# Performance work log

Hardware: AMD Instinct MI355X
Metric: run time of the kernel (lower is better)

Reference implementation:

```python
"""Hybrid diffusion / flow-matching backbone: DEPTH=2 consecutive trunk layers over latent tokens with a context prefix.

Inputs:
  x      (BATCH, SEQ, D_MODEL)     noisy latent tokens on a flattened grid (row = t // GRID_W, col = t % GRID_W)
  c      (BATCH, D_MODEL)          per-sample conditioning vector (timestep + pooled condition)
  ctx    (BATCH, CTX_LEN, D_MODEL) context tokens (un-noised prefix, no grid / position)
  c_ctx  (D_MODEL,)                learned constant conditioning vector for context tokens
  + per-layer parameters.
Output:
  (BATCH, SEQ, D_MODEL) latent stream after the layers.

Even layers: one combined input projection feeding two parallel head groups
  A: grouped-query attention (QK-RMSNorm, 2-D axial rotary on latent tokens, bidirectional, 128-query blocks;
     latent queries attend in one softmax to all latent keys + all context keys, context queries to context keys only)
  B: short gated convolution y = B * conv3(C * x_in) (centred depthwise width-3, context and latent as separate sequences)
  outputs concatenated into one output projection.
Odd layers: multi-scale pooling mixer (windows 2/4/8/16 on four channel groups, centred, cumulative-sum form,
  minus identity, per-group linear map, per-channel scale).
Every layer: adaLN-modulated pre-RMSNorm sub-layers and a ConvGLU channel mixer (centred depthwise width-3 conv on
the gate branch between up-projection and SiLU).
"""
import jax, jax.numpy as jnp
from jax import lax

D_MODEL = 1024
BATCH = 2
SEQ = 8192
DEPTH = 2

GRID_W = 64
CTX_LEN = 256
HEAD_DIM = 128
N_Q_HEADS = 4
N_KV_HEADS = 2
ATTN_WIDTH = N_Q_HEADS * HEAD_DIM
KV_WIDTH = N_KV_HEADS * HEAD_DIM
CONV_WIDTH = D_MODEL - ATTN_WIDTH
SHORT_CONV_K = 3
IN_PROJ_WIDTH = ATTN_WIDTH + 2 * KV_WIDTH + 3 * CONV_WIDTH
PROJ_SPLITS = (ATTN_WIDTH,
               ATTN_WIDTH + KV_WIDTH,
               ATTN_WIDTH + 2 * KV_WIDTH,
               ATTN_WIDTH + 2 * KV_WIDTH + CONV_WIDTH,
               ATTN_WIDTH + 2 * KV_WIDTH + 2 * CONV_WIDTH)
Q_BLOCK = 128
ROPE_THETA = 10000.0
POOL_WINDOWS = (2, 4, 8, 16)
N_POOL_GROUPS = len(POOL_WINDOWS)
POOL_GROUP = D_MODEL // N_POOL_GROUPS
D_FF = 2816
FFN_CONV_K = 3
N_MOD = 6
EPS = 1e-6
N_EVEN = (DEPTH + 1) // 2
N_ODD = DEPTH // 2


def rms_norm(x, gain):
    xf = x.astype(jnp.float32)
    y = xf * lax.rsqrt(jnp.mean(xf * xf, axis=-1, keepdims=True) + EPS)
    return (y * gain.astype(jnp.float32)).astype(x.dtype)


def modulate(h, shift, scale):
    return h * (1.0 + scale) + shift


def dwconv_centred(h, w):
    """Centred depthwise conv over positions with zero padding. h (B, N, C), w (K, C), K odd."""
    k = w.shape[0]
    p = k // 2
    n = h.shape[1]
    hp = jnp.pad(h, ((0, 0), (p, p), (0, 0)))
    return sum(hp[:, j:j + n] * w[j] for j in range(k))


def axial_rope_tables(rows):
    """cos/sin of shape (rows*GRID_W, 2 axes, HEAD_DIM//4): axis 0 = row index, axis 1 = column index."""
    row_ids = jnp.repeat(jnp.arange(rows), GRID_W).astype(jnp.float32)
    col_ids = jnp.tile(jnp.arange(GRID_W), rows).astype(jnp.float32)
    axis_dim = HEAD_DIM // 2
    inv_freq = jnp.power(ROPE_THETA, -jnp.arange(0, axis_dim, 2, dtype=jnp.float32) / axis_dim)
    ang = jnp.stack([row_ids[:, None] * inv_freq, col_ids[:, None] * inv_freq], axis=1)
    return jnp.cos(ang), jnp.sin(ang)


def apply_axial_rope(x, cos, sin):
    """x (B, N, H, HEAD_DIM): first half of dims rotated by row angle, second half by column angle."""
    b, n, h, d = x.shape
    xr = x.reshape(b, n, h, 2, 2, d // 4)
    x1, x2 = xr[..., 0, :], xr[..., 1, :]
    c = cos[None, :, None].astype(x.dtype)
    s = sin[None, :, None].astype(x.dtype)
    out = jnp.stack([x1 * c - x2 * s, x2 * c + x1 * s], axis=-2)
    return out.reshape(b, n, h, d)


def gqa_softmax(qg, k, v):
    """qg (B, Q, KVH, G, hd); k, v (B, T, KVH, hd) -> (B, Q, KVH, G, hd)."""
    scores = jnp.einsum('bqkgd,btkd->bkgqt', qg, k).astype(jnp.float32) * (HEAD_DIM ** -0.5)
    p = jax.nn.softmax(scores, axis=-1).astype(v.dtype)
    return jnp.einsum('bkgqt,btkd->bqkgd', p, v)


def latent_attention(q, k_lat, v_lat, k_ctx, v_ctx):
    """Bidirectional latent queries over all latent keys + all context keys, swept in 128-query blocks."""
    b, n, hq, hd = q.shape
    g = hq // N_KV_HEADS
    k_all = jnp.concatenate([k_ctx, k_lat], axis=1)
    v_all = jnp.concatenate([v_ctx, v_lat], axis=1)
    nblk = n // Q_BLOCK
    qb = q.reshape(b, nblk, Q_BLOCK, N_KV_HEADS, g, hd).transpose(1, 0, 2, 3, 4, 5)
    out = lax.map(lambda qblk: gqa_softmax(qblk, k_all, v_all), qb)
    return out.transpose(1, 0, 2, 3, 4, 5).reshape(b, n, hq * hd)


def context_attention(q, k, v):
    b, n, hq, hd = q.shape
    qg = q.reshape(b, n, N_KV_HEADS, hq // N_KV_HEADS, hd)
    return gqa_softmax(qg, k, v).reshape(b, n, hq * hd)


def split_projection(p, q_gain, k_gain):
    b, n, _ = p.shape
    q, k, v, gate_b, gate_c, x_in = jnp.split(p, PROJ_SPLITS, axis=-1)
    q = rms_norm(q.reshape(b, n, N_Q_HEADS, HEAD_DIM), q_gain)
    k = rms_norm(k.reshape(b, n, N_KV_HEADS, HEAD_DIM), k_gain)
    v = v.reshape(b, n, N_KV_HEADS, HEAD_DIM)
    return q, k, v, gate_b, gate_c, x_in


def even_mixer(a_lat, a_ctx, cos, sin, w_in, q_gain, k_gain, conv_w, w_out, with_ctx_out):
    """Parallel head groups: GQA attention (A) and short gated conv (B), one input / one output projection."""
    b, lc, _ = a_ctx.shape
    if with_ctx_out:
        cq, ck, cv, cgb, cgc, cxin = split_projection(a_ctx @ w_in, q_gain, k_gain)
    else:
        ckv = a_ctx @ w_in[:, ATTN_WIDTH:ATTN_WIDTH + 2 * KV_WIDTH]
        ck, cv = jnp.split(ckv, 2, axis=-1)
        ck = rms_norm(ck.reshape(b, lc, N_KV_HEADS, HEAD_DIM), k_gain)
        cv = cv.reshape(b, lc, N_KV_HEADS, HEAD_DIM)
    q, k, v, gate_b, gate_c, x_in = split_projection(a_lat @ w_in, q_gain, k_gain)
    q = apply_axial_rope(q, cos, sin)
    k = apply_axial_rope(k, cos, sin)
    attn = latent_attention(q, k, v, ck, cv)
    conv = gate_b * dwconv_centred(gate_c * x_in, conv_w)
    y_lat = jnp.concatenate([attn, conv], axis=-1) @ w_out
    y_ctx = None
    if with_ctx_out:
        c_attn = context_attention(cq, ck, cv)
        c_conv = cgb * dwconv_centred(cgc * cxin, conv_w)
        y_ctx = jnp.concatenate([c_attn, c_conv], axis=-1) @ w_out
    return y_lat, y_ctx


def pool_mixer(h, pool_w, pool_scale):
    """Multi-scale centred mean pooling minus identity per channel group, per-group linear map, per-channel scale.
    h (B, N, D); pool_w (G, D/G, D/G); pool_scale (D,)."""
    b, n, d = h.shape
    hf = h.astype(jnp.float32)
    cs = jnp.pad(jnp.cumsum(hf, axis=1), ((0, 0), (1, 0), (0, 0)))
    t = jnp.arange(n)
    groups = []
    for gi, w in enumerate(POOL_WINDOWS):
        lo = jnp.clip(t - w // 2, 0, n)
        hi = jnp.clip(t + w - w // 2, 0, n)
        sl = slice(gi * POOL_GROUP, (gi + 1) * POOL_GROUP)
        csg = cs[:, :, sl]
        mean = (csg[:, hi] - csg[:, lo]) / (hi - lo).astype(jnp.float32)[None, :, None]
        groups.append(mean - hf[:, :, sl])
    pooled = jnp.stack(groups, axis=2).astype(h.dtype)
    mixed = jnp.einsum('bngc,gce->bnge', pooled, pool_w).reshape(b, n, d)
    return mixed * pool_scale


def conv_glu(h, w_up, conv_w, conv_b, w_down):
    """Gated MLP with centred depthwise conv on the gate branch before SiLU."""
    gate, val = jnp.split(h @ w_up, 2, axis=-1)
    gate = dwconv_centred(gate, conv_w) + conv_b
    return (jax.nn.silu(gate) * val) @ w_down


def setup_inputs(seed: int = 0) -> dict:
    key = jax.random.key(seed)
    ks = jax.random.split(key, 24)
    f32 = jnp.float32
    nrm = lambda k, shape, s: jax.random.normal(k, shape, f32) * s
    d = D_MODEL
    return {
        "x": nrm(ks[0], (BATCH, SEQ, d), 1.0),
        "c": nrm(ks[1], (BATCH, d), 1.0),
        "ctx": nrm(ks[2], (BATCH, CTX_LEN, d), 1.0),
        "c_ctx": nrm(ks[3], (d,), 1.0),
        "ada_w": nrm(ks[4], (DEPTH, d, N_MOD * d), 0.5 * d ** -0.5),
        "ada_b": nrm(ks[5], (DEPTH, N_MOD * d), 0.02),
        "mix_norm": 1.0 + nrm(ks[6], (DEPTH, d), 0.02),
        "ffn_norm": 1.0 + nrm(ks[7], (DEPTH, d), 0.02),
        "even_w_in": nrm(ks[8], (N_EVEN, d, IN_PROJ_WIDTH), d ** -0.5),
        "even_q_gain": 1.0 + nrm(ks[9], (N_EVEN, HEAD_DIM), 0.02),
        "even_k_gain": 1.0 + nrm(ks[10], (N_EVEN, HEAD_DIM), 0.02),
        "even_conv_w": nrm(ks[11], (N_EVEN, SHORT_CONV_K, CONV_WIDTH), SHORT_CONV_K ** -0.5),
        "even_w_out": nrm(ks[12], (N_EVEN, ATTN_WIDTH + CONV_WIDTH, d), (ATTN_WIDTH + CONV_WIDTH) ** -0.5),
        "odd_pool_w": nrm(ks[13], (N_ODD, N_POOL_GROUPS, POOL_GROUP, POOL_GROUP), POOL_GROUP ** -0.5),
        "odd_pool_scale": 1.0 + nrm(ks[14], (N_ODD, d), 0.02),
        "ffn_w_up": nrm(ks[15], (DEPTH, d, 2 * D_FF), d ** -0.5),
        "ffn_conv_w": nrm(ks[16], (DEPTH, FFN_CONV_K, D_FF), FFN_CONV_K ** -0.5),
        "ffn_conv_b": nrm(ks[17], (DEPTH, D_FF), 0.02),
        "ffn_w_down": nrm(ks[18], (DEPTH, D_FF, d), D_FF ** -0.5),
    }


def reference(x, c, ctx, c_ctx, ada_w, ada_b, mix_norm, ffn_norm, even_w_in, even_q_gain, even_k_gain,
              even_conv_w, even_w_out, odd_pool_w, odd_pool_scale, ffn_w_up, ffn_conv_w, ffn_conv_b, ffn_w_down):
    b, n, d = x.shape
    rows = n // GRID_W
    cos, sin = axial_rope_tables(rows)
    silu_c = jax.nn.silu(c)
    silu_cc = jax.nn.silu(c_ctx)
    h_ctx = ctx
    for l in range(DEPTH):
        ctx_later = any(j % 2 == 0 for j in range(l + 1, DEPTH))
        need_ctx = (l % 2 == 0) or ctx_later
        mod_lat = (silu_c @ ada_w[l] + ada_b[l])[:, None, :]
        sh1, sc1, g1, sh2, sc2, g2 = jnp.split(mod_lat, N_MOD, axis=-1)
        a_lat = modulate(rms_norm(x, mix_norm[l]), sh1, sc1)
        if need_ctx:
            mod_ctx = (silu_cc @ ada_w[l] + ada_b[l])[None, None, :]
            csh1, csc1, cg1, csh2, csc2, cg2 = jnp.split(mod_ctx, N_MOD, axis=-1)
            a_ctx = modulate(rms_norm(h_ctx, mix_norm[l]), csh1, csc1)
        if l % 2 == 0:
            e = l // 2
            y_lat, y_ctx = even_mixer(a_lat, a_ctx, cos, sin, even_w_in[e], even_q_gain[e], even_k_gain[e],
                                      even_conv_w[e], even_w_out[e], ctx_later)
        else:
            o = l // 2
            y_lat = pool_mixer(a_lat, odd_pool_w[o], odd_pool_scale[o])
            y_ctx = pool_mixer(a_ctx, odd_pool_w[o], odd_pool_scale[o]) if ctx_later else None
        x = x + g1 * y_lat
        f_lat = modulate(rms_norm(x, ffn_norm[l]), sh2, sc2)
        x = x + g2 * conv_glu(f_lat, ffn_w_up[l], ffn_conv_w[l], ffn_conv_b[l], ffn_w_down[l])
        if ctx_later:
            h_ctx = h_ctx + cg1 * y_ctx
            f_ctx = modulate(rms_norm(h_ctx, ffn_norm[l]), csh2, csc2)
            h_ctx = h_ctx + cg2 * conv_glu(f_ctx, ffn_w_up[l], ffn_conv_w[l], ffn_conv_b[l], ffn_w_down[l])
    return x
```

## Files before the change

kernel.hip:

```cpp
#include <hip/hip_runtime.h>
#include <hip/hip_bf16.h>
#include <cstdio>
#include <cstdint>
#include <type_traits>

#ifndef MK_N_LAUNCHES
#define MK_N_LAUNCHES 1
#endif

#ifndef DBG_MAXPH
#define DBG_MAXPH 13
#ifndef PROBE_FLAGS
#define PROBE_FLAGS 0
#endif
#endif
#define LAS __attribute__((address_space(3)))
#define GAS __attribute__((address_space(1)))
typedef unsigned short bf16_t;
typedef short bf16x8 __attribute__((ext_vector_type(8)));
typedef float f32x4 __attribute__((ext_vector_type(4)));
typedef float f32x2 __attribute__((ext_vector_type(2)));
typedef unsigned u32x4 __attribute__((ext_vector_type(4)));
typedef unsigned u32x2 __attribute__((ext_vector_type(2)));
typedef __bf16 bf16x2_t __attribute__((ext_vector_type(2)));

constexpr int DM = 1024, SEQ = 8192, NB = 2, MROWS = NB * SEQ, CTXL = 256, MCTX = NB * CTXL, MALL = MROWS + MCTX;
constexpr int NIN = 2560, DFF = 2816, NUP = 2 * DFF, SKV = CTXL + SEQ;
constexpr int NMOD = 6 * DM;
constexpr float EPS = 1e-6f;
constexpr int NTHREADS = 512, NWAVES = 8;

constexpr size_t al256(size_t x) { return (x + 255) & ~(size_t)255; }
constexpr size_t WS_CTL = 0, CTL_BYTES = 1u << 20;
constexpr size_t WS_MODF = CTL_BYTES;
constexpr size_t WS_TAB = WS_MODF + al256((size_t)2 * 3 * NMOD * 4);
constexpr size_t WS_BIN = WS_TAB + al256((size_t)192 * 32 * 8);
constexpr size_t WS_BUP = WS_BIN + al256((size_t)3 * NIN * 4);
constexpr size_t WS_GP = WS_BUP + al256((size_t)4 * NUP * 4);
constexpr size_t WS_RSTD0 = WS_GP + al256(256 * 4);
constexpr size_t WS_SSQ = WS_RSTD0 + al256((size_t)MALL * 4);
constexpr size_t SSQ_BYTES = al256((size_t)MROWS * 16 * 4);
constexpr size_t WS_HALO = WS_SSQ + 3 * SSQ_BYTES;
constexpr size_t WS_WIN = WS_HALO + al256((size_t)64 * 22 * 6 * 128 * 4);
constexpr size_t WS_WOUT = WS_WIN + al256((size_t)3 * NIN * DM * 2);
constexpr size_t WS_WPOOL = WS_WOUT + al256((size_t)DM * DM * 2);
constexpr size_t WS_WUP = WS_WPOOL + al256((size_t)4 * 256 * 256 * 2);
constexpr size_t WS_WDN = WS_WUP + al256((size_t)4 * NUP * DM * 2);
constexpr size_t WS_XB = WS_WDN + al256((size_t)2 * DM * DFF * 2);
constexpr size_t WS_R2 = WS_XB + al256((size_t)MALL * DM * 2);
constexpr size_t WS_Q = WS_R2;
constexpr size_t WS_KA = WS_Q + al256((size_t)MROWS * 512 * 2);
constexpr size_t WS_VA = WS_KA + al256((size_t)NB * SKV * 256 * 2);
constexpr size_t WS_BU = WS_VA + al256((size_t)NB * SKV * 256 * 2);
constexpr size_t WS_CC = WS_BU + al256((size_t)MROWS * DM * 2);
constexpr size_t WS_END = WS_CC + al256((size_t)MROWS * DM * 2);
constexpr size_t WS_H = WS_R2;
constexpr size_t WS_PL = WS_R2;
static_assert(WS_H + (size_t)MROWS * DFF * 2 <= WS_END, "H overlay");
constexpr size_t WS_XE = WS_END;
constexpr size_t WS_TOP = WS_XE + (size_t)64 * 4 * 16 * 256 * 4;
static_assert(WS_TOP <= (size_t)256 * 1024 * 1024, "workspace");

constexpr int RING_BYTES = 131072;
constexpr int XCH_OFF = RING_BYTES;
constexpr int MISC_OFF = XCH_OFF + 16384;
constexpr int LDS_BYTES = MISC_OFF + 256;

__device__ __forceinline__ unsigned cvtpk(float lo, float hi) { f32x2 v = {lo, hi}; bf16x2_t b = __builtin_convertvector(v, bf16x2_t); return __builtin_bit_cast(unsigned, b); }
__device__ __forceinline__ void st16_wt(void* p, u32x4 w) { asm volatile("global_store_dwordx4 %0, %1, off sc1\n\ts_nop 1" :: "v"(p), "v"(w) : "memory"); }
__device__ __forceinline__ void st8_wt(void* p, u32x2 w) { asm volatile("global_store_dwordx2 %0, %1, off sc1\n\ts_nop 1" :: "v"(p), "v"(w) : "memory"); }
__device__ __forceinline__ float bflo(unsigned w) { return __uint_as_float(w << 16); }
__device__ __forceinline__ float bfhi(unsigned w) { return __uint_as_float(w & 0xffff0000u); }
__device__ __forceinline__ float silu_f(float x) { return x * __builtin_amdgcn_rcpf(1.0f + __builtin_amdgcn_exp2f(-1.4426950408889634f * x)); }
__device__ __forceinline__ float wave_sum(float v) {
#pragma unroll
    for (int o = 1; o < 64; o <<= 1) v += __shfl_xor(v, o);
    return v;
}
#define LDS_WAIT() asm volatile("s_waitcnt lgkmcnt(0)" ::: "memory")
#define VM_WAIT() asm volatile("s_waitcnt vmcnt(0)" ::: "memory")
#define RLX_AGENT __ATOMIC_RELAXED, __HIP_MEMORY_SCOPE_AGENT

__device__ __forceinline__ int map_in(int o) {
    if (o < 768) { const int base = o & ~127, d = o & 127, a = d >> 6, hf = (d >> 5) & 1, i = d & 31; return base + 2 * (a * 32 + i) + hf; }
    if (o < 1536) return o;
    const int s = (o >= 2048) ? 1 : 0, ch = o - (s ? 2048 : 1536); return 1536 + 256 * (ch >> 7) + 128 * s + (ch & 127);
}
__device__ __forceinline__ int map_up(int o) { const int s = (o >= DFF) ? 1 : 0, ch = o - s * DFF; return 256 * (ch >> 7) + 128 * s + (ch & 127); }

struct Args {
    const float *x, *c, *ctx, *c_ctx, *ada_w, *ada_b, *mix_norm, *ffn_norm, *w_in, *q_gain, *k_gain, *conv_w, *w_out, *pool_w, *pool_scale, *w_up, *fconv_w, *fconv_b, *w_down;
    float* out; unsigned char* ws; int ph_lo, ph_hi, grid, pad;
    int prog[16];
};
typedef const Args __attribute__((address_space(4))) KArgs;

namespace pg8 {
constexpr int BM = 256, BK = 64, HALF = 128, HTB = HALF * BK * 2, NXCD = 8, WGM = 8;
__host__ __device__ __forceinline__ int lds_byte(int r, int c) { const int st = (r >> 4) * 2 + (c >> 5), rr = r & 15, cc = c & 31, ob = rr * 64 + cc * 2; return st * 1024 + (ob ^ (((ob >> 9) & 1) << 5)); }
__host__ __device__ __forceinline__ void stage_rc(int b, int& R, int& C) { const int st = b / 1024, sb = b % 1024, swz = sb ^ (((sb >> 9) & 1) << 5); R = (st >> 1) * 16 + swz / 64; C = (st & 1) * 32 + (swz % 64) / 2; }
__host__ __device__ __forceinline__ int perm32(int rho) { const int n = rho >> 4, i = rho & 15; return 8 * (i >> 2) + 4 * n + (i & 3); }

struct Unit { int pm, pn; };
struct Gemm { const bf16_t* A; int lda; int acol; const bf16_t* Bt; int ldb; int K; size_t bbatch; };

struct StaticOrder {
    int nM, nN, nwg, G, c;
    __device__ void init(int M, int N, int G_, int c_) { nM = M / BM; nN = N / BM; nwg = nM * nN; G = G_; c = c_; }
    __device__ __forceinline__ void tile(int L, Unit& u) const {
        int wgid = L; { const int q = nwg / NXCD, r = nwg % NXCD, xcd = wgid % NXCD, off = wgid / NXCD; wgid = (xcd < r ? xcd * (q + 1) : r * (q + 1) + (xcd - r) * q) + off; }
        const int nig = WGM * nN, gid = wgid / nig, fm = gid * WGM, gsz = (nM - fm) < WGM ? (nM - fm) : WGM;
        u.pm = fm + ((wgid % nig) % gsz); u.pn = (wgid % nig) / gsz;
    }
    __device__ __forceinline__ bool next(int i, Unit& u) const { const long L = (long)i * G + c; if (L >= nwg) return false; tile((int)L, u); return true; }
};
struct InProjOrder {
    StaticOrder so;
    __device__ void init(int G_, int c_) { so.init(MROWS, NIN, G_, c_); }
    __device__ __forceinline__ bool next(int i, Unit& u) const {
        const long L = (long)i * so.G + so.c; if (L >= so.nwg + 4) return false;
        if (L < so.nwg) { so.tile((int)L, u); return true; }
        const int k = (int)L - so.nwg; u.pm = 64 + (k >> 1); u.pn = 2 + (k & 1); return true;
    }
};

template <class Epi, class Sched>
__device__ __forceinline__ void gemm_phase(LAS unsigned char* lds, LAS unsigned char* xlds, const Gemm g, const Sched& S, const Epi& E, const int tid, const int pmode = 0) {
    const int wid = __builtin_amdgcn_readfirstlane(tid >> 6), lane = tid & 63, wr = wid >> 2, wc = wid & 3, fr = lane & 15, fq = lane >> 4;
    const int K = g.K, nt = K / BK;
    unsigned voffA, voffB;
    { int R, C; stage_rc(tid * 16, R, C); const int Rb = Epi::PERM ? ((R & ~31) + perm32(R & 31)) : R;
      voffA = (unsigned)(R * g.lda + C) * 2u; voffB = (unsigned)(Rb * g.ldb + C) * 2u; }
    const size_t p2A = (size_t)64 * g.lda * 2, p2B = (size_t)64 * g.ldb * 2;
    const size_t kstep = (size_t)(BK * 2);
    const size_t hstepA = (size_t)HALF * g.lda * 2, hstepB = (size_t)HALF * g.ldb * 2;
    const unsigned ldsw = (unsigned)wid * 1024u;
    int aoff = lds_byte(wr * 64 + fr, fq * 8), boff = lds_byte(wc * 32 + fr, fq * 8) + 4 * HTB; asm volatile("" : "+v"(aoff), "+v"(boff));
#define PG8_SA(b, h) (((b) * 2 + (h)) * HTB)
#define PG8_SB(b, h) ((4 + (b) * 2 + (h)) * HTB)
#define PG8_STAGE_(bufoff, gbase, vo, p2) do { if (!(pmode & 2)) _Pragma("unroll") for (int _i = 0; _i < 2; ++_i) \
        __builtin_amdgcn_global_load_lds((const unsigned*)((const char*)(gbase) + (size_t)_i * (p2) + (vo)), (LAS unsigned*)(lds + (bufoff) + ldsw + _i * 8192), 16, 0, 0); } while (0)
#define PG8_STAGE(bufoff, gbase, which) PG8_STAGE_##which(bufoff, gbase)
#define PG8_STAGE_offA(bufoff, gbase) PG8_STAGE_(bufoff, gbase, voffA, p2A)
#define PG8_STAGE_offB(bufoff, gbase) PG8_STAGE_(bufoff, gbase, voffB, p2B)
#define PG8_LDA(dst, b, h) do { _Pragma("unroll") for (int m = 0; m < 4; ++m) _Pragma("unroll") for (int k = 0; k < 2; ++k) dst[m][k] = *(const LAS bf16x8*)(lds + aoff + (PG8_SA(b, h) + m * 2048 + k * 1024)); } while (0)
#define PG8_LDB(dst, b, h) do { _Pragma("unroll") for (int n = 0; n < 2; ++n) _Pragma("unroll") for (int k = 0; k < 2; ++k) dst[n][k] = *(const LAS bf16x8*)(lds + boff + (((b) * 2 + (h)) * HTB + n * 2048 + k * 1024)); } while (0)
#define PG8_MMA(ai, bj, At, Bt) do { __builtin_amdgcn_s_setprio(1); if (!(pmode & 1)) _Pragma("unroll") for (int m = 0; m < 4; ++m) _Pragma("unroll") for (int n = 0; n < 2; ++n) _Pragma("unroll") for (int k = 0; k < 2; ++k) \
        acc[ai][bj][m][n] = __builtin_amdgcn_mfma_f32_16x16x32_bf16(Bt[n][k], At[m][k], acc[ai][bj][m][n], 0, 0, 0); __builtin_amdgcn_s_setprio(0); } while (0)
#define PG8_WAIT_V(n) asm volatile("s_waitcnt vmcnt(" #n ")" ::: "memory")
#define PG8_WAIT_L(n) asm volatile("s_waitcnt lgkmcnt(" #n ")" ::: "memory")
#define PG8_BAR __builtin_amdgcn_s_barrier()
#define PG8_SCHED __builtin_amdgcn_sched_barrier(0)
#define PG8_UA(u) ((const char*)g.A + ((size_t)(u).pm * BM * g.lda + (size_t)(u).pn * g.acol) * 2)
#define PG8_UB(u) ((const char*)g.Bt + (size_t)(u).pn * BM * g.ldb * 2 + (size_t)((u).pm >= 64 ? 2 : ((u).pm >= 32 ? 1 : 0)) * g.bbatch)
    Unit cur, nxt; int ui = 0;
    if (!S.next(0, cur)) return;
    f32x4 acc[2][2][4][2];
#pragma unroll
    for (int a = 0; a < 2; ++a)
#pragma unroll
        for (int b = 0; b < 2; ++b)
#pragma unroll
            for (int m = 0; m < 4; ++m)
#pragma unroll
                for (int n = 0; n < 2; ++n) acc[a][b][m][n] = (f32x4){0.f, 0.f, 0.f, 0.f};
    bf16x8 At[4][2], B0[2][2], B1[2][2];
    const char* cA = PG8_UA(cur); const char* cB = PG8_UB(cur);
    PG8_STAGE(PG8_SB(0, 0), cB, offB); PG8_STAGE(PG8_SB(0, 1), cB + hstepB, offB); PG8_STAGE(PG8_SA(0, 0), cA, offA); PG8_STAGE(PG8_SA(0, 1), cA + hstepA, offA);
    if (wr == 1) PG8_BAR;
    PG8_WAIT_V(2); PG8_BAR;
    PG8_STAGE(PG8_SB(1, 0), cB + kstep, offB); PG8_STAGE(PG8_SA(1, 0), cA + kstep, offA); PG8_STAGE(PG8_SB(1, 1), cB + hstepB + kstep, offB);
    PG8_WAIT_V(6); PG8_BAR;
    for (;;) {
        const bool has_next = S.next(ui + 1, nxt);
        const char* nA = has_next ? PG8_UA(nxt) : cA; const char* nB = has_next ? PG8_UB(nxt) : cB;
        for (int t = 0; t < nt; t += 2) {
            const bool last = (t == nt - 2);
            const char* a1 = cA + (size_t)(t + 1) * kstep;
            const char* a2 = last ? nA : cA + (size_t)(t + 2) * kstep; const char* b2 = last ? nB : cB + (size_t)(t + 2) * kstep;
            const char* a3 = a2 + kstep; const char* b3 = b2 + kstep;
            PG8_LDB(B0, 0, 0); PG8_LDB(B1, 0, 1); PG8_SCHED; PG8_LDA(At, 0, 0); PG8_STAGE(PG8_SA(1, 1), a1 + hstepA, offA);
            PG8_WAIT_V(8); PG8_WAIT_L(0); PG8_BAR; PG8_MMA(0, 0, At, B0); PG8_MMA(0, 1, At, B1); PG8_BAR; PG8_SCHED;
            PG8_LDA(At, 0, 1); PG8_STAGE(PG8_SB(0, 0), b2, offB); PG8_STAGE(PG8_SB(0, 1), b2 + hstepB, offB); PG8_STAGE(PG8_SA(0, 0), a2, offA);
            PG8_WAIT_V(8); PG8_WAIT_L(0); PG8_BAR; PG8_MMA(1, 0, At, B0); PG8_MMA(1, 1, At, B1); PG8_BAR; PG8_SCHED;
            PG8_LDB(B0, 1, 0); PG8_LDB(B1, 1, 1); PG8_SCHED; PG8_LDA(At, 1, 0); PG8_STAGE(PG8_SA(0, 1), a2 + hstepA, offA);
            PG8_WAIT_V(8); PG8_WAIT_L(0); PG8_BAR; PG8_MMA(0, 0, At, B0); PG8_MMA(0, 1, At, B1); PG8_BAR; PG8_SCHED;
            PG8_LDA(At, 1, 1); PG8_STAGE(PG8_SB(1, 0), b3, offB); PG8_STAGE(PG8_SB(1, 1), b3 + hstepB, offB); PG8_STAGE(PG8_SA(1, 0), a3, offA);
            PG8_WAIT_V(8); PG8_WAIT_L(0); PG8_BAR; PG8_MMA(1, 0, At, B0); PG8_MMA(1, 1, At, B1); PG8_BAR; PG8_SCHED;
        }
        if (wr == 0) PG8_BAR;
        E(acc, cur, wr, wc, fr, fq, xlds, wid, lane);
        if (!has_next) break;
#pragma unroll
        for (int a = 0; a < 2; ++a)
#pragma unroll
            for (int b = 0; b < 2; ++b)
#pragma unroll
                for (int m = 0; m < 4; ++m)
#pragma unroll
                    for (int n = 0; n < 2; ++n) acc[a][b][m][n] = (f32x4){0.f, 0.f, 0.f, 0.f};
        cur = nxt; cA = nA; cB = nB; ++ui;
        if (wr == 1) PG8_BAR;
    }
    PG8_WAIT_V(0);
    PG8_BAR;
#undef PG8_SA
#undef PG8_SB
#undef PG8_STAGE
#undef PG8_STAGE_
#undef PG8_STAGE_offA
#undef PG8_STAGE_offB
#undef PG8_LDA
#undef PG8_LDB
#undef PG8_MMA
#undef PG8_UA
#undef PG8_UB
}
#define EPI_BAR() do { asm volatile("s_waitcnt lgkmcnt(0)" ::: "memory"); __builtin_amdgcn_s_barrier(); asm volatile("" ::: "memory"); } while (0)

struct EpiInProj {
    static constexpr bool PERM = true;
    unsigned char* wsb;
    __device__ __forceinline__ void operator()(f32x4 (&acc)[2][2][4][2], const Unit& u, int wr_, int wc_, int fr_, int fq_, LAS unsigned char* xlds, int wid, int lane) const {
        int wr = wr_, wc = wc_; asm volatile("" : "+s"(wr), "+s"(wc));
        int ln_; asm volatile("v_mbcnt_lo_u32_b32 %0, -1, 0\n\tv_mbcnt_hi_u32_b32 %0, -1, %0" : "=v"(ln_));
        const int fr = ln_ & 15, fq = ln_ >> 4; (void)fr_; (void)fq_;
        GAS unsigned char* ws = (GAS unsigned char*)wsb; asm volatile("" : "+s"(ws));
        const float* rstd0 = (const float*)(ws + WS_RSTD0); const float* bias = (const float*)(ws + WS_BIN); const float* gperm = (const float*)(ws + WS_GP); const f32x2* tab = (const f32x2*)(ws + WS_TAB);
        bf16_t* Q = (bf16_t*)(ws + WS_Q); bf16_t* KA = (bf16_t*)(ws + WS_KA); bf16_t* VA = (bf16_t*)(ws + WS_VA); bf16_t* BU = (bf16_t*)(ws + WS_BU);
        const int pm = u.pm, pn = u.pn;
        const int vec = pm < 32 ? 0 : (pm < 64 ? 1 : 2);
        const int c8 = wc * 32 + fq * 8;
        const float* bp = bias + vec * NIN + pn * 256 + c8;
        {
            f32x4 bv[2][2];
#pragma unroll
            for (int bj = 0; bj < 2; ++bj)
#pragma unroll
                for (int n = 0; n < 2; ++n) bv[bj][n] = *(const f32x4*)(bp + bj * 128 + 4 * n);
            float rs[2][4];
#pragma unroll
            for (int ai = 0; ai < 2; ++ai)
#pragma unroll
                for (int m = 0; m < 4; ++m) rs[ai][m] = rstd0[pm * 256 + ai * 128 + wr * 64 + m * 16 + fr];
#pragma unroll
            for (int ai = 0; ai < 2; ++ai) {
#pragma unroll
                for (int m = 0; m < 4; ++m)
#pragma unroll
                    for (int bj = 0; bj < 2; ++bj)
#pragma unroll
                        for (int n = 0; n < 2; ++n) acc[ai][bj][m][n] = acc[ai][bj][m][n] * rs[ai][m] + bv[bj][n];
            }
        }
        if (pn <= 2) {
            LAS float* X = (LAS float*)xlds;
#pragma unroll
            for (int ai = 0; ai < 2; ++ai)
#pragma unroll
                for (int m = 0; m < 4; ++m)
#pragma unroll
                    for (int bj = 0; bj < 2; ++bj) { const f32x4 a = acc[ai][bj][m][0], b = acc[ai][bj][m][1];
                        float s = (a[0] * a[0] + a[1] * a[1]) + (a[2] * a[2] + a[3] * a[3]) + (b[0] * b[0] + b[1] * b[1]) + (b[2] * b[2] + b[3] * b[3]);
                        s += __shfl_xor(s, 16); s += __shfl_xor(s, 32);
                        if (fq == 0) X[(ai * 128 + wr * 64 + m * 16 + fr) * 8 + bj * 4 + wc] = s; }
            EPI_BAR();
            const float* gp = gperm + (pn == 2 ? 128 : 0) + c8;
            const f32x4 g0 = *(const f32x4*)(gp), g1 = *(const f32x4*)(gp + 4);
            f32x4 cr[2][2];
#define ROPE_LOAD(g_) do { const int rt_ = ((g_) >> 2) * 128 + wr * 64 + ((g_) & 3) * 16 + fr, t_ = (pm * 256 + rt_) & (SEQ - 1); const int base_ = (wc >= 2) ? (128 * 32 + (t_ & 63) * 32) : ((t_ >> 6) * 32); \
                const f32x2* tp_ = tab + base_ + (wc & 1) * 16 + fq * 4; cr[(g_) & 1][0] = *(const f32x4*)(tp_); cr[(g_) & 1][1] = *(const f32x4*)(tp_ + 2); } while (0)
            if (pm < 64) { ROPE_LOAD(0); }
#pragma unroll
            for (int ai = 0; ai < 2; ++ai)
#pragma unroll
                for (int m = 0; m < 4; ++m) {
                    const int rt = ai * 128 + wr * 64 + m * 16 + fr, row = pm * 256 + rt;
                    f32x4 c0 = {1.f, 0.f, 1.f, 0.f}, c1 = {1.f, 0.f, 1.f, 0.f};
                    if (pm < 64) { c0 = cr[(ai * 4 + m) & 1][0]; c1 = cr[(ai * 4 + m) & 1][1]; }
                    if (pm < 64 && ai * 4 + m + 1 < 8) ROPE_LOAD(ai * 4 + m + 1);
#pragma unroll
                    for (int bj = 0; bj < 2; ++bj) {
                        const f32x4 p4 = *(const LAS f32x4*)(X + rt * 8 + bj * 4);
                        const float rn = __builtin_amdgcn_rsqf(((p4[0] + p4[1]) + (p4[2] + p4[3])) * (1.0f / 128.0f) + EPS);
                        f32x4 a = acc[ai][bj][m][0] * rn * g0, b = acc[ai][bj][m][1] * rn * g1;
                        f32x4 ra = {a[0] * c0[0] - a[1] * c0[1], a[1] * c0[0] + a[0] * c0[1], a[2] * c0[2] - a[3] * c0[3], a[3] * c0[2] + a[2] * c0[3]};
                        f32x4 rb = {b[0] * c1[0] - b[1] * c1[1], b[1] * c1[0] + b[0] * c1[1], b[2] * c1[2] - b[3] * c1[3], b[3] * c1[2] + b[2] * c1[3]};
                        u32x4 w; w.x = cvtpk(ra[0], ra[1]); w.y = cvtpk(ra[2], ra[3]); w.z = cvtpk(rb[0], rb[1]); w.w = cvtpk(rb[2], rb[3]);
                        if (pn < 2) st16_wt(Q + (size_t)row * 512 + pn * 256 + bj * 128 + c8, w);
                        else { const size_t krow = pm < 64 ? (size_t)(pm >> 5) * SKV + CTXL + (row & (SEQ - 1)) : (size_t)(pm - 64) * SKV + rt;
                            st16_wt(KA + krow * 256 + bj * 128 + c8, w); }
                    }
                    asm volatile("" ::: "memory");
                }
#undef ROPE_LOAD
        } else if (pn == 3) {
#pragma unroll
            for (int ai = 0; ai < 2; ++ai)
#pragma unroll
                for (int m = 0; m < 4; ++m) { const int rt = ai * 128 + wr * 64 + m * 16 + fr, row = pm * 256 + rt;
                    const size_t krow = pm < 64 ? (size_t)(pm >> 5) * SKV + CTXL + (row & (SEQ - 1)) : (size_t)(pm - 64) * SKV + rt;
#pragma unroll
                    for (int bj = 0; bj < 2; ++bj) { const f32x4 a = acc[ai][bj][m][0], b = acc[ai][bj][m][1];
                        u32x4 w; w.x = cvtpk(a[0], a[1]); w.y = cvtpk(a[2], a[3]); w.z = cvtpk(b[0], b[1]); w.w = cvtpk(b[2], b[3]);
                        st16_wt(VA + krow * 256 + bj * 128 + c8, w); } }
        } else if (pn <= 5) {
#pragma unroll
            for (int ai = 0; ai < 2; ++ai)
#pragma unroll
                for (int m = 0; m < 4; ++m) { const size_t row = (size_t)pm * 256 + ai * 128 + wr * 64 + m * 16 + fr;
#pragma unroll
                    for (int bj = 0; bj < 2; ++bj) { const f32x4 a = acc[ai][bj][m][0], b = acc[ai][bj][m][1];
                        u32x4 w; w.x = cvtpk(a[0], a[1]); w.y = cvtpk(a[2], a[3]); w.z = cvtpk(b[0], b[1]); w.w = cvtpk(b[2], b[3]);
                        st16_wt(BU + row * DM + (pn - 4) * 256 + bj * 128 + c8, w); } }
        } else {
#pragma unroll
            for (int ai = 0; ai < 2; ++ai)
#pragma unroll
                for (int m = 0; m < 4; ++m) { const size_t row = (size_t)pm * 256 + ai * 128 + wr * 64 + m * 16 + fr;
                    const f32x4 a = acc[ai][0][m][0] * acc[ai][1][m][0], b = acc[ai][0][m][1] * acc[ai][1][m][1];
                    u32x4 w; w.x = cvtpk(a[0], a[1]); w.y = cvtpk(a[2], a[3]); w.z = cvtpk(b[0], b[1]); w.w = cvtpk(b[2], b[3]);
                    st16_wt(BU + row * DM + 512 + (pn - 6) * 128 + c8, w); }
        }
    }
};

struct EpiResid {
    static constexpr bool PERM = false;
    unsigned char* wsb; const KArgs* kpb; int k, probe;
    template <int RIN, int OUTF>
    __device__ __forceinline__ void body(f32x4 (&acc)[2][2][4][2], const Unit& u, int wr, int wc, int fr, int fq, GAS unsigned char* ws, const KArgs* kp) const {
        float* xout = kp->out;
        const float* resid32 = nullptr; (void)resid32;
        const bf16_t* xb = (const bf16_t*)(ws + WS_XB);
        bf16_t* outb = (bf16_t*)(ws + ((probe && k != 3) ? WS_TOP : WS_XB));
        const int gate_i = k == 0 ? 2 * DM : (k == 1 ? 5 * DM : (k == 2 ? 3 * NMOD + 2 * DM : 3 * NMOD + 5 * DM));
        const float* gate = (const float*)(ws + WS_MODF) + gate_i;
        const int gstride = NMOD;
        const int has_next = (OUTF || probe) ? 0 : 1;
        float* ssq = (float*)(ws + WS_SSQ + (size_t)(k == 3 ? 0 : k) * SSQ_BYTES);
        const int pm = u.pm, pn = u.pn, b = pm >> 5;
        const int col0 = pn * 256 + wc * 32 + 4 * fq;
        float ssum[8];
#pragma unroll
        for (int gi = 0; gi < 8; ++gi) ssum[gi] = 0.f;
        f32x4 gva[2][2], gsa[2][2];
        const float* gsp = kp->pool_scale;
#pragma unroll
        for (int bj = 0; bj < 2; ++bj)
#pragma unroll
            for (int n = 0; n < 2; ++n) { const int c = col0 + bj * 128 + n * 16; gva[bj][n] = *(const f32x4*)(gate + b * gstride + c); gsa[bj][n] = *(const f32x4*)(gsp + c); }
        asm volatile("" ::: "memory");
#pragma unroll
        for (int bj = 0; bj < 2; ++bj)
#pragma unroll
            for (int n = 0; n < 2; ++n) gva[bj][n] = k == 2 ? gva[bj][n] * gsa[bj][n] : gva[bj][n];
#pragma unroll
        for (int bj = 0; bj < 2; ++bj) {
            f32x4 gv[2]; gv[0] = gva[bj][0]; gv[1] = gva[bj][1];
            typedef typename std::conditional<RIN == 0, f32x4, u32x2>::type rin_t;
            rin_t rb[4][2];
#define RES_LOAD(g_) do { int fr_o = fr; asm volatile("" : "+v"(fr_o)); const size_t rw_ = (size_t)pm * 256 + ((g_) >> 2) * 128 + wr * 64 + ((g_) & 3) * 16 + fr_o;       \
            _Pragma("unroll") for (int n = 0; n < 2; ++n) { const size_t o_ = rw_ * DM + col0 + bj * 128 + n * 16; \
                if constexpr (RIN == 0) rb[(g_) & 3][n] = *(const f32x4*)(resid32 + o_); else rb[(g_) & 3][n] = *(const u32x2*)(xb + o_); } } while (0)
            RES_LOAD(0); RES_LOAD(1); RES_LOAD(2);
#pragma unroll
            for (int gi = 0; gi < 8; ++gi) {
                const int ai = gi >> 2, m = gi & 3;
                int fr_s = fr; asm volatile("" : "+v"(fr_s));
                const size_t row = (size_t)pm * 256 + ai * 128 + wr * 64 + m * 16 + fr_s;
                if (gi + 3 < 8) RES_LOAD(gi + 3);
#pragma unroll
                for (int n = 0; n < 2; ++n) { const size_t off = row * DM + col0 + bj * 128 + n * 16;
                    f32x4 r;
                    if constexpr (RIN == 0) r = rb[gi & 3][n]; else { const u32x2 rw = rb[gi & 3][n]; r[0] = bflo(rw.x); r[1] = bfhi(rw.x); r[2] = bflo(rw.y); r[3] = bfhi(rw.y); }
                    const f32x4 o = r + gv[n] * acc[ai][bj][m][n];
                    if constexpr (OUTF) __builtin_nontemporal_store(o, (f32x4*)(xout + off));
                    else { u32x2 w_; w_.x = cvtpk(o[0], o[1]); w_.y = cvtpk(o[2], o[3]);
                        if (k == 1) *(u32x2*)(outb + off) = w_; else __builtin_nontemporal_store(w_, (u32x2*)(outb + off));
                        if (k == 1 && ((gi == 0 && wr == 0 && fr < 8) || (gi == 7 && wr == 1 && fr >= 8)))
                            *(u32x2*)((bf16_t*)(ws + WS_XE) + ((size_t)(pm * 4 + pn) * 16 + fr) * 256 + wc * 32 + 4 * fq + bj * 128 + n * 16) = w_; }
                    if (has_next) { ssum[gi] += (o[0] * o[0] + o[1] * o[1]) + (o[2] * o[2] + o[3] * o[3]); asm volatile("" : "+v"(ssum[gi])); } }
            }
#undef RES_LOAD
        }
        if (has_next) {
#pragma unroll
            for (int gi = 0; gi < 8; ++gi) { const size_t row = (size_t)pm * 256 + (gi >> 2) * 128 + wr * 64 + (gi & 3) * 16 + fr;
                float s = ssum[gi]; s += __shfl_xor(s, 16); s += __shfl_xor(s, 32); if (fq == 0) ssq[row * 16 + pn * 4 + wc] = s; }
        }
    }
    __device__ __forceinline__ void operator()(f32x4 (&acc)[2][2][4][2], const Unit& u, int wr_, int wc_, int fr_, int fq_, LAS unsigned char* xlds, int wid, int lane) const {
        int wr = wr_, wc = wc_; asm volatile("" : "+s"(wr), "+s"(wc));
        int ln_; asm volatile("v_mbcnt_lo_u32_b32 %0, -1, 0\n\tv_mbcnt_hi_u32_b32 %0, -1, %0" : "=v"(ln_));
        const int fr = ln_ & 15, fq = ln_ >> 4; (void)fr_; (void)fq_;
        GAS unsigned char* ws = (GAS unsigned char*)wsb; const KArgs* kp = kpb; asm volatile("" : "+s"(ws), "+s"(kp));
        if (k == 3) body<1, 1>(acc, u, wr, wc, fr, fq, ws, kp);
        else body<1, 0>(acc, u, wr, wc, fr, fq, ws, kp);
    }
};

__device__ __forceinline__ float dpp_f(float old, float src, int ctrl_sel) {
    const int o = __float_as_int(old), s = __float_as_int(src); int r;
    if (ctrl_sel == 0) r = __builtin_amdgcn_update_dpp(o, s, 0x111, 0xF, 0xF, false);
    else if (ctrl_sel == 1) r = __builtin_amdgcn_update_dpp(o, s, 0x101, 0xF, 0xF, false);
    else if (ctrl_sel == 2) r = __builtin_amdgcn_update_dpp(o, s, 0x121, 0xF, 0xF, false);
    else r = __builtin_amdgcn_update_dpp(o, s, 0x12F, 0xF, 0xF, false);
    return __int_as_float(r);
}
struct EpiFfnUp {
    static constexpr bool PERM = true;
    unsigned char* wsb; const KArgs* kpb; int l, cheap;
    __device__ __forceinline__ void operator()(f32x4 (&acc)[2][2][4][2], const Unit& u, int wr_, int wc_, int fr_, int fq_, LAS unsigned char* xlds, int wid, int lane) const {
        int wr = wr_, wc = wc_; asm volatile("" : "+s"(wr), "+s"(wc));
        int ln_; asm volatile("v_mbcnt_lo_u32_b32 %0, -1, 0\n\tv_mbcnt_hi_u32_b32 %0, -1, %0" : "=v"(ln_));
        const int fr = ln_ & 15, fq = ln_ >> 4; (void)fr_; (void)fq_;
        GAS unsigned char* ws = (GAS unsigned char*)wsb; const KArgs* kp = kpb; asm volatile("" : "+s"(ws), "+s"(kp));
        const float* ssq = (const float*)(ws + WS_SSQ + (size_t)(l ? 2 : 0) * SSQ_BYTES);
        const float* bias = (const float*)(ws + WS_BUP) + (size_t)l * 2 * NUP;
        const float* cw = kp->fconv_w + (size_t)l * 3 * DFF; const float* cb = kp->fconv_b + (size_t)l * DFF;
        bf16_t* H = (bf16_t*)(ws + WS_H); float* halo = (float*)(ws + WS_HALO);
        const int pm = u.pm, pn = u.pn, b = pm >> 5;
        const int c8 = wc * 32 + fq * 8, ch0 = pn * 128 + c8;
        if (cheap) {
#pragma unroll
            for (int ai = 0; ai < 2; ++ai)
#pragma unroll
                for (int m = 0; m < 4; ++m) { const size_t row = (size_t)pm * 256 + ai * 128 + wr * 64 + m * 16 + fr;
                    const f32x4 a = acc[ai][0][m][0] * acc[ai][1][m][0], c = acc[ai][0][m][1] * acc[ai][1][m][1];
                    u32x4 w; w.x = cvtpk(a[0], a[1]); w.y = cvtpk(a[2], a[3]); w.z = cvtpk(c[0], c[1]); w.w = cvtpk(c[2], c[3]);
                    *(u32x4*)(H + row * DFF + ch0) = w; }
            return;
        }
        const float* bp = bias + b * NUP + pn * 256 + c8;
        f32x4 bv[2][2], w0[2], w1[2], w2[2], cbv[2];
#pragma unroll
        for (int bj = 0; bj < 2; ++bj)
#pragma unroll
            for (int n = 0; n < 2; ++n) bv[bj][n] = *(const f32x4*)(bp + bj * 128 + 4 * n);
        LAS float* RS = (LAS float*)(xlds + 4096);
        volatile LAS int* RSPM = (volatile LAS int*)(xlds + 4096 + 1024);
        if (*RSPM != pm) {
            const int t = (wr * 4 + wc) * 64 + ln_, r = t >> 1, hf = t & 1; (void)wid; (void)lane;
            const f32x4* sp = (const f32x4*)(ssq + ((size_t)pm * 256 + r) * 16 + hf * 8); const f32x4 s0 = sp[0], s1 = sp[1];
            float tot = ((s0[0] + s0[1]) + (s0[2] + s0[3])) + ((s1[0] + s1[1]) + (s1[2] + s1[3]));
            tot += __shfl_xor(tot, 1);
            if (hf == 0) RS[r] = __builtin_amdgcn_rsqf(tot * (1.0f / DM) + EPS);
            EPI_BAR();
            if (t == 0) *RSPM = pm;
        }
#pragma unroll
        for (int ai = 0; ai < 2; ++ai)
#pragma unroll
            for (int m = 0; m < 4; ++m) { const float rs = RS[ai * 128 + wr * 64 + m * 16 + fr];
#pragma unroll
                for (int bj = 0; bj < 2; ++bj)
#pragma unroll
                    for (int n = 0; n < 2; ++n) acc[ai][bj][m][n] = acc[ai][bj][m][n] * rs + bv[bj][n]; }
        w0[0] = *(const f32x4*)(cw + ch0); w1[0] = *(const f32x4*)(cw + DFF + ch0); w2[0] = *(const f32x4*)(cw + 2 * DFF + ch0); cbv[0] = *(const f32x4*)(cb + ch0);
        LAS float* E = (LAS float*)xlds;
        if (fr == 0) {
#pragma unroll
            for (int ai = 0; ai < 2; ++ai)
#pragma unroll
                for (int n = 0; n < 2; ++n) *(LAS f32x4*)(E + ((ai * 2 + wr) * 2 + 0) * 128 + c8 + 4 * n) = acc[ai][0][0][n];
        }
        if (fr == 15) {
#pragma unroll
            for (int ai = 0; ai < 2; ++ai)
#pragma unroll
                for (int n = 0; n < 2; ++n) *(LAS f32x4*)(E + ((ai * 2 + wr) * 2 + 1) * 128 + c8 + 4 * n) = acc[ai][0][3][n];
        }
        EPI_BAR();
        w0[1] = *(const f32x4*)(cw + ch0 + 4); w1[1] = *(const f32x4*)(cw + DFF + ch0 + 4); w2[1] = *(const f32x4*)(cw + 2 * DFF + ch0 + 4); cbv[1] = *(const f32x4*)(cb + ch0 + 4);
        u32x2 hp0[4];
#pragma unroll
        for (int ai = 0; ai < 2; ++ai) {
#pragma unroll
            for (int n = 0; n < 2; ++n) {
                const int blk = ai * 2 + wr;
                const f32x4 eprev = blk > 0 ? *(const LAS f32x4*)(E + ((blk - 1) * 2 + 1) * 128 + c8 + 4 * n) : (f32x4){0.f, 0.f, 0.f, 0.f};
                const f32x4 enext = blk < 3 ? *(const LAS f32x4*)(E + ((blk + 1) * 2 + 0) * 128 + c8 + 4 * n) : (f32x4){0.f, 0.f, 0.f, 0.f};
#pragma unroll
                for (int m = 0; m < 4; ++m) {
                    const int rt = ai * 128 + wr * 64 + m * 16 + fr; const size_t row = (size_t)pm * 256 + rt;
                    f32x4 hv, pc;
#pragma unroll
                    for (int j = 0; j < 4; ++j) {
                        const float g = acc[ai][0][m][n][j];
                        float upe, dne;
                        if (m > 0) upe = dpp_f(0.f, acc[ai][0][m - 1][n][j], 2); else upe = eprev[j];
                        if (m < 3) dne = dpp_f(0.f, acc[ai][0][m + 1][n][j], 3); else dne = enext[j];
                        const float up = dpp_f(upe, g, 0), dn = dpp_f(dne, g, 1);
                        const float cv = w0[n][j] * up + w1[n][j] * g + w2[n][j] * dn + cbv[n][j];
                        pc[j] = cv; hv[j] = silu_f(cv) * acc[ai][1][m][n][j];
                    }
                    if (n == 0) { hp0[m].x = cvtpk(hv[0], hv[1]); hp0[m].y = cvtpk(hv[2], hv[3]); }
                    else { u32x4 w; w.x = hp0[m].x; w.y = hp0[m].y; w.z = cvtpk(hv[0], hv[1]); w.w = cvtpk(hv[2], hv[3]);
                        st16_wt(H + row * DFF + ch0, w); }
                    if ((m == 0 && blk == 0 && fr == 0) || (m == 3 && blk == 3 && fr == 15)) {
                        float* hp = halo + ((size_t)(pm * 22 + pn) * 6 + (m == 0 ? 0 : 3)) * 128 + c8 + 4 * n;
                        *(f32x4*)(hp) = pc; *(f32x4*)(hp + 128) = acc[ai][1][m][n]; *(f32x4*)(hp + 256) = acc[ai][0][m][n];
                    }
                }
                asm volatile("" ::: "memory");
            }
        }
    }
};
}

namespace attn {
using bf16 = __hip_bfloat16;
using s16x4 = __attribute__((ext_vector_type(4))) short;
using f32x16 = __attribute__((ext_vector_type(16))) float;
constexpr int D = 128, NW = 8, QBLK = 32, KVBLK = 64;
constexpr float SCALE = 0.088388347648318440f;
constexpr float THR = 8.f;
constexpr int LDQ = 512, LDK = 256, LDO = 1024;
constexpr size_t SHM_V = KVBLK * D * 2, SHM_K = KVBLK * D * 2, SHM_ATTN = 2 * SHM_V + 2 * SHM_K + NW * 64 * 4;
#define KSWZ(row, colB) ((row) * 256 + ((colB) ^ (((row) & 7) << 4)))
#define SBAR() __builtin_amdgcn_sched_barrier(0)
__device__ __forceinline__ int crow(int r, int hi) { return (r & 3) + 8 * (r >> 2) + 4 * hi; }
__device__ __forceinline__ unsigned cvtpk_a(float lo, float hi) { unsigned r; asm volatile("v_cvt_pk_bf16_f32 %0, %1, %2" : "=v"(r) : "v"(lo), "v"(hi)); return r; }
__device__ __forceinline__ bf16x8 ld8(const bf16* p) { return *reinterpret_cast<const bf16x8*>(p); }

__device__ __forceinline__ void partialSM(f32x16& p0, f32x16& p1, float& m_reg, float& mn, float& alpha) {
  constexpr float C = SCALE * 1.4426950408889634f;
  float pmax = p0[0]; for (int r = 1; r < 16; ++r) pmax = fmaxf(pmax, p0[r]); for (int r = 0; r < 16; ++r) pmax = fmaxf(pmax, p1[r]);
  { auto rr = __builtin_amdgcn_permlane32_swap(__float_as_uint(pmax), __float_as_uint(pmax), false, false);
    pmax = fmaxf(__uint_as_float(rr[0]), __uint_as_float(rr[1])); }
  if (__builtin_expect(__all(pmax - m_reg <= THR / SCALE), 1)) { mn = m_reg; alpha = 1.f; }
  else { mn = fmaxf(m_reg, pmax); alpha = __builtin_amdgcn_exp2f((m_reg - mn) * C); m_reg = mn; }
  float mnC = -mn * C;
  for (int r = 0; r < 16; ++r) p0[r] = fmaf(p0[r], C, mnC); for (int r = 0; r < 16; ++r) p1[r] = fmaf(p1[r], C, mnC);
  for (int r = 0; r < 16; ++r) p0[r] = __builtin_amdgcn_exp2f(p0[r]);
}
__device__ __forceinline__ void finishSM(f32x16& p0, f32x16& p1, float alpha, float& l_reg, bf16x8& pa0, bf16x8& pa1, bf16x8& pa2, bf16x8& pa3) {
  for (int r = 0; r < 16; ++r) p1[r] = __builtin_amdgcn_exp2f(p1[r]);
  float ps = 0; for (int r = 0; r < 16; ++r) ps += p0[r]; for (int r = 0; r < 16; ++r) ps += p1[r];
  { auto rr = __builtin_amdgcn_permlane32_swap(__float_as_uint(ps), __float_as_uint(ps), false, false);
    ps = __uint_as_float(rr[0]) + __uint_as_float(rr[1]); }
  l_reg = l_reg * alpha + ps;
#define PK4(P, BASE, OUT) do { unsigned a0 = cvtpk_a(P[BASE + 0], P[BASE + 1]), a1 = cvtpk_a(P[BASE + 2], P[BASE + 3]);   \
    unsigned b0 = cvtpk_a(P[BASE + 4], P[BASE + 5]), b1 = cvtpk_a(P[BASE + 6], P[BASE + 7]);                              \
    auto r0 = __builtin_amdgcn_permlane32_swap(a0, b0, false, false); auto r1 = __builtin_amdgcn_permlane32_swap(a1, b1, false, false); \
    u32x4 w = {r0[0], r1[0], r0[1], r1[1]}; OUT = *reinterpret_cast<bf16x8*>(&w); } while (0)
  PK4(p0, 0, pa0); PK4(p0, 8, pa1); PK4(p1, 0, pa2); PK4(p1, 8, pa3);
#undef PK4
}
__device__ __forceinline__ void qkt(f32x16& p0, f32x16& p1, const bf16* Ks, const bf16x8* qr, int r32, int hi) {
  p0 = f32x16{}; p1 = f32x16{};
  for (int d0 = 0; d0 < 8; ++d0) { int cb = (d0 * 16 + hi * 8) * 2;
    bf16x8 b0 = *reinterpret_cast<const bf16x8*>((const char*)Ks + KSWZ(r32, cb));
    bf16x8 b1 = *reinterpret_cast<const bf16x8*>((const char*)Ks + KSWZ(32 + r32, cb));
    p0 = __builtin_amdgcn_mfma_f32_32x32x16_bf16(b0, qr[d0], p0, 0, 0, 0);
    p1 = __builtin_amdgcn_mfma_f32_32x32x16_bf16(b1, qr[d0], p1, 0, 0, 0); }
}
__device__ __forceinline__ int v_st(int k, int c) { const int kk = (k & ~0xC) | ((k & 4) << 1) | ((k & 8) >> 1); return ((kk >> 3) * 4 + (c >> 5)) * 512 + ((kk & 7) * 32 + (c & 31)) * 2; }
__device__ __forceinline__ int v_rd_base(int lane) { return ((lane & 3) << 3) | (((lane >> 2) & 3) << 6) | (((lane >> 4) & 1) << 5) | (((lane >> 5) & 1) << 8); }
constexpr int v_rd_off(int d0, int ks, int half) { return d0 * 512 + ks * 4096 + half * 2048; }
template <int OFF> __device__ __forceinline__ s16x4 tr_read(int vb) {
  s16x4 r; asm volatile("ds_read_b64_tr_b16 %0, %1 offset:%2" : "=&v"(r) : "v"(vb), "i"(OFF) : "memory"); return r;
}
template <int D0> __device__ __forceinline__ void pv_one(f32x16& od, int vb, bf16x8 pa0, bf16x8 pa1, bf16x8 pa2, bf16x8 pa3) {
  const s16x4 l0 = tr_read<v_rd_off(D0, 0, 0)>(vb), h0 = tr_read<v_rd_off(D0, 0, 1)>(vb), l1 = tr_read<v_rd_off(D0, 1, 0)>(vb), h1 = tr_read<v_rd_off(D0, 1, 1)>(vb);
  const s16x4 l2 = tr_read<v_rd_off(D0, 2, 0)>(vb), h2 = tr_read<v_rd_off(D0, 2, 1)>(vb), l3 = tr_read<v_rd_off(D0, 3, 0)>(vb), h3 = tr_read<v_rd_off(D0, 3, 1)>(vb);
  asm volatile("s_waitcnt lgkmcnt(0)" ::: "memory"); SBAR();
#define PK(L, H) (bf16x8){L[0], L[1], L[2], L[3], H[0], H[1], H[2], H[3]}
  od = __builtin_amdgcn_mfma_f32_32x32x16_bf16(pa0, PK(l0, h0), od, 0, 0, 0);
  od = __builtin_amdgcn_mfma_f32_32x32x16_bf16(pa1, PK(l1, h1), od, 0, 0, 0);
  od = __builtin_amdgcn_mfma_f32_32x32x16_bf16(pa2, PK(l2, h2), od, 0, 0, 0);
  od = __builtin_amdgcn_mfma_f32_32x32x16_bf16(pa3, PK(l3, h3), od, 0, 0, 0);
#undef PK
}
__device__ __forceinline__ void pv_d0(f32x16* o, int vb, bf16x8 pa0, bf16x8 pa1, bf16x8 pa2, bf16x8 pa3) {
  pv_one<0>(o[0], vb, pa0, pa1, pa2, pa3); pv_one<1>(o[1], vb, pa0, pa1, pa2, pa3); pv_one<2>(o[2], vb, pa0, pa1, pa2, pa3); pv_one<3>(o[3], vb, pa0, pa1, pa2, pa3);
}

__device__ __forceinline__ void attn_dense_body(const bf16* Qb, const bf16* Kh, const bf16* Vh, bf16* Ob, int seq, char* lds, const int tid) {
  const int wid = tid >> 6, lane = tid & 63, r32 = lane & 31, hi = lane >> 5;
  bf16* V_lds = (bf16*)lds; bf16* K_lds = (bf16*)(lds + 2 * SHM_V);
  float* ws = (float*)(lds + 2 * SHM_V + 2 * SHM_K) + wid * 64; float* li_l = ws; float* al_l = ws + 32;
  float m_reg = -1e30f, l_reg = 0; f32x16 o[4] = {}; bf16x8 qr[8];
  const bf16* Qw = Qb + (long)(wid * QBLK + r32) * LDQ + hi * 8;
#pragma unroll
  for (int d0 = 0; d0 < 8; ++d0) qr[d0] = ld8(Qw + d0 * 16);
  const int sr = tid >> 4, sc = (tid & 15) * 8, vst0 = v_st(sr, sc), vst1 = v_st(32 + sr, sc);
  const int vb0 = (int)(uintptr_t)V_lds + v_rd_base(lane);
  struct { bf16x8 vs0, vs1, ks0, ks1; } sr_[2];
  const unsigned lo0 = (unsigned)((sr * LDK + sc) * 2), lo1 = lo0 + (unsigned)(32 * LDK * 2);
#define SLOAD(i, k0) do { const char* vt_ = (const char*)Vh + (size_t)(k0) * (LDK * 2); const char* kt_ = (const char*)Kh + (size_t)(k0) * (LDK * 2); \
    sr_[i].vs0 = *(const bf16x8*)(vt_ + lo0); sr_[i].vs1 = *(const bf16x8*)(vt_ + lo1); \
    sr_[i].ks0 = *(const bf16x8*)(kt_ + lo0); sr_[i].ks1 = *(const bf16x8*)(kt_ + lo1); } while (0)
#define SWRITE(b, i) do { *(bf16x8*)((char*)V_lds + (b) * SHM_V + vst0) = sr_[i].vs0;          \
    *(bf16x8*)((char*)V_lds + (b) * SHM_V + vst1) = sr_[i].vs1; int kc = sc * 2;               \
    *(bf16x8*)((char*)K_lds + (b) * SHM_K + KSWZ(sr, kc)) = sr_[i].ks0;                       \
    *(bf16x8*)((char*)K_lds + (b) * SHM_K + KSWZ(32 + sr, kc)) = sr_[i].ks1; } while (0)
#define SWAIT() asm volatile("s_waitcnt vmcnt(4)" ::: "memory")
#define RESC(a) do { if (__any((a) < 1.f)) { if (hi == 0) al_l[r32] = (a); asm volatile("s_waitcnt lgkmcnt(0)" ::: "memory"); \
    for (int d = 0; d < 4; ++d) for (int r = 0; r < 16; ++r) o[d][r] *= al_l[crow(r, hi)]; } } while (0)
  f32x16 pA0, pA1, pB0, pB1; float mnA, mnB, alA, alB; bf16x8 pa0, pa1, pa2, pa3; const int NT = seq / KVBLK;
  constexpr int SE = 0, SO = 1;
  SLOAD(SE, 0); asm volatile("s_waitcnt vmcnt(0)" ::: "memory"); SWRITE(0, SE); __syncthreads();
  qkt(pA0, pA1, K_lds, qr, r32, hi); partialSM(pA0, pA1, m_reg, mnA, alA);
  SLOAD(SO, KVBLK); if (2 < NT) SLOAD(SE, 2 * KVBLK);
  SWAIT(); SWRITE(1, SO); __syncthreads();
  for (int j = 1; j + 1 < NT; j += 2) {
    SBAR(); qkt(pB0, pB1, (bf16*)((char*)K_lds + SHM_K), qr, r32, hi);
    finishSM(pA0, pA1, alA, l_reg, pa0, pa1, pa2, pa3); SBAR();
    SLOAD(SO, (j + 2) * KVBLK); SBAR();
    pv_d0(o, vb0, pa0, pa1, pa2, pa3); partialSM(pB0, pB1, m_reg, mnB, alB);
    __syncthreads(); SWAIT(); SWRITE(0, SE);
    RESC(alB); __syncthreads();
    SBAR(); qkt(pA0, pA1, K_lds, qr, r32, hi);
    finishSM(pB0, pB1, alB, l_reg, pa0, pa1, pa2, pa3); SBAR();
    if (j + 3 < NT) SLOAD(SE, (j + 3) * KVBLK); SBAR();
    pv_d0(o, vb0 + (int)SHM_V, pa0, pa1, pa2, pa3); partialSM(pA0, pA1, m_reg, mnA, alA);
    __syncthreads(); SWAIT(); SWRITE(1, SO);
    RESC(alA); __syncthreads();
  }
  SBAR(); qkt(pB0, pB1, (bf16*)((char*)K_lds + SHM_K), qr, r32, hi);
  finishSM(pA0, pA1, alA, l_reg, pa0, pa1, pa2, pa3); SBAR();
  pv_d0(o, vb0, pa0, pa1, pa2, pa3); partialSM(pB0, pB1, m_reg, mnB, alB);
  __syncthreads(); RESC(alB);
  finishSM(pB0, pB1, alB, l_reg, pa0, pa1, pa2, pa3); SBAR();
  pv_d0(o, vb0 + (int)SHM_V, pa0, pa1, pa2, pa3);
  if (hi == 0) li_l[r32] = l_reg; asm volatile("s_waitcnt lgkmcnt(0)" ::: "memory");
  float rli[16];
#pragma unroll
  for (int r = 0; r < 16; ++r) rli[r] = __builtin_amdgcn_rcpf(li_l[crow(r, hi)]);
  { int r32e = r32, hie = hi; asm volatile("" : "+v"(r32e), "+v"(hie));
    bf16* Ow = Ob + (wid * QBLK + 4 * hie) * LDO + r32e;
#pragma unroll
    for (int r = 0; r < 16; ++r) { const int orow = (r & 3) + 8 * (r >> 2);
#pragma unroll
      for (int d0 = 0; d0 < 4; ++d0) Ow[orow * LDO + d0 * 32] = __float2bfloat16(o[d0][r] * rli[r]); } }
#undef SLOAD
#undef SWRITE
#undef SWAIT
#undef RESC
}
#undef KSWZ
#undef SBAR
}

#define XB_TMO      128
#define XB_XCNT(j)  (256  + 64 * (j))
#define XB_XSUB(j)  (1280 + 64 * (j))
#define XB_XGEN(j)  (2304 + 64 * (j))
#define XB_TOP      3328
#define XB_TOPGEN   3392
#define XCD_BAR_WORDS 3456
#define XB_SPIN_CAP (1u << 18)
__device__ __forceinline__ unsigned xb_ld(unsigned* p)              { return __hip_atomic_load(p, __ATOMIC_RELAXED, __HIP_MEMORY_SCOPE_AGENT); }
__device__ __forceinline__ unsigned xb_add(unsigned* p, unsigned v) { return __hip_atomic_fetch_add(p, v, __ATOMIC_RELAXED, __HIP_MEMORY_SCOPE_AGENT); }
__device__ __forceinline__ unsigned xb_xcc_id() { return (unsigned)__builtin_amdgcn_s_getreg((3 << 11) | 20) & 0xFu; }
#define XB_SPIN(cond, bar) do { unsigned _sp = 0; while (cond) { __builtin_amdgcn_s_sleep(1); \
    if ((++_sp & 255u) == 0u) { if (xb_ld(&(bar)[XB_TMO])) break; if (_sp > XB_SPIN_CAP) { atomicAdd(&(bar)[XB_TMO], 1u); break; } } } } while (0)
struct XcdBarrier { unsigned* bar; unsigned x; unsigned G; volatile LAS unsigned* st; };
__device__ __forceinline__ XcdBarrier xcd_barrier_post(unsigned* bar, volatile LAS unsigned* st, unsigned G, bool t0) {
    XcdBarrier b; b.bar = bar; b.x = xb_xcc_id(); b.st = st; b.G = G;
    if (t0) (void)xb_add(&bar[XB_XCNT(b.x)], 1u);
    return b;
}
__device__ __forceinline__ void xcd_barrier_complete(unsigned* bar, unsigned x, unsigned G, unsigned& nloc, unsigned& nx) {
    unsigned sum, cnt, mine, sp = 0u;
    for (;;) {
        sum = 0u; cnt = 0u; mine = 0u;
#pragma unroll
        for (unsigned j = 0; j < 16; ++j) { const unsigned c = xb_ld(&bar[XB_XCNT(j)]); sum += c; cnt += (c > 0u) ? 1u : 0u; mine = (j == x) ? c : mine; }
        if (sum == G) break;
        __builtin_amdgcn_s_sleep(1);
        if ((++sp & 255u) == 0u) { if (xb_ld(&bar[XB_TMO])) break; if (sp > XB_SPIN_CAP) { atomicAdd(&bar[XB_TMO], 1u); break; } }
    }
    nloc = mine > 0u ? mine : 1u; nx = cnt > 0u ? cnt : 1u;
}
__device__ __forceinline__ void xcd_barrier(const XcdBarrier& b, bool t0) {
    asm volatile("s_waitcnt vmcnt(0)" ::: "memory");
    __syncthreads();
    if (t0) {
        unsigned* bar = b.bar;
        __builtin_amdgcn_s_waitcnt(0);
        unsigned nloc = b.st[0], nx = b.st[1];
        if (nloc == 0u) { xcd_barrier_complete(bar, b.x, b.G, nloc, nx); b.st[0] = nloc; b.st[1] = nx; }
        const unsigned old = xb_add(&bar[XB_XSUB(b.x)], 1u);
        const unsigned gen = old / nloc;
        if (old + 1u == (gen + 1u) * nloc) {
            __builtin_amdgcn_fence(__ATOMIC_RELEASE, "agent");
            asm volatile("s_waitcnt vmcnt(0)" ::: "memory");
            const unsigned og = xb_add(&bar[XB_TOP], 1u);
            const unsigned tg = og / nx;
            if (og + 1u == (tg + 1u) * nx) xb_add(&bar[XB_TOPGEN], 1u);
            else XB_SPIN(xb_ld(&bar[XB_TOPGEN]) == tg, bar);
            __builtin_amdgcn_fence(__ATOMIC_ACQUIRE, "agent");
            xb_add(&bar[XB_XGEN(b.x)], 1u);
            asm volatile("s_waitcnt vmcnt(0)" ::: "memory");
        } else {
            XB_SPIN(xb_ld(&bar[XB_XGEN(b.x)]) == gen, bar);
            __builtin_amdgcn_fence(__ATOMIC_ACQUIRE, "agent");
            asm volatile("s_waitcnt vmcnt(0)" ::: "memory");
        }
    }
    __syncthreads();
}


template <int NV>
__device__ __forceinline__ float gemv64(const float* W, int ldw, int col0, const LAS float* vecs, LAS float* red, int tid) {
    const int cg = tid & 15, kg = tid >> 4;
    f32x4 a[NV];
#pragma unroll
    for (int v = 0; v < NV; ++v) a[v] = (f32x4){0.f, 0.f, 0.f, 0.f};
    const float* wp = W + (size_t)kg * ldw + col0 + cg * 4;
    f32x4 w[32];
#pragma unroll
    for (int i = 0; i < 32; ++i) w[i] = __builtin_nontemporal_load((const f32x4*)(wp + (size_t)i * 32 * ldw));
    asm volatile("" ::: "memory");
#pragma unroll
    for (int i = 0; i < 32; ++i) { const int k = kg + 32 * i;
#pragma unroll
        for (int v = 0; v < NV; ++v) a[v] += w[i] * vecs[v * 1024 + k]; }
#pragma unroll
    for (int v = 0; v < NV; ++v) *(LAS f32x4*)(red + (kg * 16 + cg) * (4 * NV) + v * 4) = a[v];
    LDS_WAIT(); __syncthreads();
    float s = 0.f;
    if (tid < 64 * NV) { const int v = tid >> 6, c = tid & 63;
#pragma unroll 8
        for (int g = 0; g < 32; ++g) s += red[(g * 16 + (c >> 2)) * (4 * NV) + v * 4 + (c & 3)]; }
    __syncthreads();
    return s;
}

template <int MAP>
__device__ __forceinline__ void transpose_item(const float* W, int K, int N, bf16_t* WT, LAS float* scr, int item, int lane) {
    const int nblk = N / 32, kb = item / nblk, nb = item % nblk, k0 = 64 * kb, n0 = 32 * nb;
    f32x4 v[8];
#pragma unroll
    for (int i = 0; i < 8; ++i) v[i] = __builtin_nontemporal_load((const f32x4*)(W + (size_t)(k0 + 8 * i + (lane >> 3)) * N + n0 + 4 * (lane & 7)));
#pragma unroll
    for (int i = 0; i < 8; ++i) { LAS float* d = scr + (8 * i + (lane >> 3)) * 33 + 4 * (lane & 7); d[0] = v[i][0]; d[1] = v[i][1]; d[2] = v[i][2]; d[3] = v[i][3]; }
    LDS_WAIT(); asm volatile("" ::: "memory");
    const int c = lane & 7;
#pragma unroll
    for (int j = 0; j < 4; ++j) { const int n = (lane >> 3) + 8 * j; const LAS float* sp = scr + (8 * c) * 33 + n;
        u32x4 o; o.x = cvtpk(sp[0 * 33], sp[1 * 33]); o.y = cvtpk(sp[2 * 33], sp[3 * 33]); o.z = cvtpk(sp[4 * 33], sp[5 * 33]); o.w = cvtpk(sp[6 * 33], sp[7 * 33]);
        const int src = n0 + n; const int dst = MAP == 1 ? map_in(src) : (MAP == 2 ? map_up(src) : src);
        *(u32x4*)(WT + (size_t)dst * K + k0 + 8 * c) = o; }
    LDS_WAIT(); asm volatile("" ::: "memory");
}


template <int HW>
__device__ __forceinline__ void pool_rows32(const bf16_t* xb, const bf16_t* xe_prev, const bf16_t* xe_next, int tile0, int t0, float rs_l, f32x4 nv, bf16_t* dst) {
    constexpr int NW = 8 + 2 * HW;
#define PR_PTR(t) ({ const int tc_ = (t) < 0 ? 0 : ((t) >= SEQ ? SEQ - 1 : (t)); const int tl_ = tc_ - tile0; \
        (tl_ < 0) ? xe_prev + (size_t)(16 + tl_) * 256 : ((tl_ >= 256) ? xe_next + (size_t)(tl_ - 256) * 256 : xb + (size_t)tc_ * DM); })
#define PR_RS(t) __int_as_float(__builtin_amdgcn_readlane(__float_as_int(rs_l), (t) - t0 + 8))
#define PR_CVT(w_) ((f32x4){bflo((w_).x), bfhi((w_).x), bflo((w_).y), bfhi((w_).y)})
    f32x4 win[NW]; u32x2 raw[NW + 24];
#pragma unroll
    for (int j = 0; j < NW + 24; ++j) raw[j] = *(const u32x2*)PR_PTR(t0 - HW + j);
#pragma unroll
    for (int j = 0; j < NW; ++j) win[j] = PR_CVT(raw[j]) * PR_RS(t0 - HW + j);
#pragma unroll
    for (int blk = 0; blk < 4; ++blk) {
        f32x4 S = win[0];
#pragma unroll
        for (int j = 1; j < 2 * HW; ++j) S += win[j];
#pragma unroll
        for (int o = 0; o < 8; ++o) { const int t = t0 + 8 * blk + o;
            const int a0 = t - HW < 0 ? 0 : t - HW, e0 = t + HW > SEQ ? SEQ : t + HW;
            const f32x4 pv = (S * (1.0f / (float)(e0 - a0)) - win[o + HW]) * nv;
            u32x2 w; w.x = cvtpk(pv[0], pv[1]); w.y = cvtpk(pv[2], pv[3]);
            *(u32x2*)(dst + (size_t)t * DM) = w;
            S += win[o + 2 * HW]; S -= win[o]; }
        if (blk < 3) {
#pragma unroll
            for (int j = 0; j < 2 * HW; ++j) win[j] = win[j + 8];
#pragma unroll
            for (int j = 0; j < 8; ++j) win[2 * HW + j] = PR_CVT(raw[NW + 8 * blk + j]) * PR_RS(t0 - HW + 8 * (blk + 1) + 2 * HW + j);
        }
    }
#undef PR_PTR
#undef PR_RS
#undef PR_CVT
}

__device__ __forceinline__ void transpose_item_in(const float* W, bf16_t* WT, const float* nrm, const float* sc0, LAS float* scr, int item, int lane) {
    constexpr int K = DM, N = NIN;
    const int nblk = N / 32, kb = item / nblk, nb = item % nblk, k0 = 64 * kb, n0 = 32 * nb;
    f32x4 v[8];
#pragma unroll
    for (int i = 0; i < 8; ++i) v[i] = __builtin_nontemporal_load((const f32x4*)(W + (size_t)(k0 + 8 * i + (lane >> 3)) * N + n0 + 4 * (lane & 7)));
    const int c = lane & 7;
    const f32x4 na = *(const f32x4*)(nrm + k0 + 8 * c), nb4 = *(const f32x4*)(nrm + k0 + 8 * c + 4);
#pragma unroll
    for (int i = 0; i < 8; ++i) { LAS float* d = scr + (8 * i + (lane >> 3)) * 33 + 4 * (lane & 7); d[0] = v[i][0]; d[1] = v[i][1]; d[2] = v[i][2]; d[3] = v[i][3]; }
    LDS_WAIT(); asm volatile("" ::: "memory");
#pragma unroll
    for (int vv = 0; vv < 3; ++vv) {
        const float* sc = sc0 + (size_t)vv * NMOD;
        const f32x4 sa = na * (1.0f + *(const f32x4*)(sc + k0 + 8 * c)), sb = nb4 * (1.0f + *(const f32x4*)(sc + k0 + 8 * c + 4));
#pragma unroll
        for (int j = 0; j < 4; ++j) { const int n = (lane >> 3) + 8 * j; const LAS float* sp = scr + (8 * c) * 33 + n;
            u32x4 o; o.x = cvtpk(sp[0 * 33] * sa[0], sp[1 * 33] * sa[1]); o.y = cvtpk(sp[2 * 33] * sa[2], sp[3 * 33] * sa[3]); o.z = cvtpk(sp[4 * 33] * sb[0], sp[5 * 33] * sb[1]); o.w = cvtpk(sp[6 * 33] * sb[2], sp[7 * 33] * sb[3]);
            *(u32x4*)(WT + (size_t)vv * N * K + (size_t)map_in(n0 + n) * K + k0 + 8 * c) = o; }
    }
    LDS_WAIT(); asm volatile("" ::: "memory");
}
__device__ __forceinline__ void transpose_item_up(const float* W, bf16_t* WT, const float* nrm, const float* sc0, const float* sc1, LAS float* scr, int item, int lane) {
    constexpr int K = DM, N = NUP;
    const int nblk = N / 32, kb = item / nblk, nb = item % nblk, k0 = 64 * kb, n0 = 32 * nb;
    f32x4 v[8];
#pragma unroll
    for (int i = 0; i < 8; ++i) v[i] = __builtin_nontemporal_load((const f32x4*)(W + (size_t)(k0 + 8 * i + (lane >> 3)) * N + n0 + 4 * (lane & 7)));
    const int c = lane & 7;
    const f32x4 na = *(const f32x4*)(nrm + k0 + 8 * c), nb4 = *(const f32x4*)(nrm + k0 + 8 * c + 4);
    const f32x4 s0a = na * (1.0f + *(const f32x4*)(sc0 + k0 + 8 * c)), s0b = nb4 * (1.0f + *(const f32x4*)(sc0 + k0 + 8 * c + 4));
    const f32x4 s1a = na * (1.0f + *(const f32x4*)(sc1 + k0 + 8 * c)), s1b = nb4 * (1.0f + *(const f32x4*)(sc1 + k0 + 8 * c + 4));
#pragma unroll
    for (int i = 0; i < 8; ++i) { LAS float* d = scr + (8 * i + (lane >> 3)) * 33 + 4 * (lane & 7); d[0] = v[i][0]; d[1] = v[i][1]; d[2] = v[i][2]; d[3] = v[i][3]; }
    LDS_WAIT(); asm volatile("" ::: "memory");
#pragma unroll
    for (int j = 0; j < 4; ++j) { const int n = (lane >> 3) + 8 * j; const LAS float* sp = scr + (8 * c) * 33 + n;
        const float w0 = sp[0 * 33], w1 = sp[1 * 33], w2 = sp[2 * 33], w3 = sp[3 * 33], w4 = sp[4 * 33], w5 = sp[5 * 33], w6 = sp[6 * 33], w7 = sp[7 * 33];
        u32x4 o0, o1;
        o0.x = cvtpk(w0 * s0a[0], w1 * s0a[1]); o0.y = cvtpk(w2 * s0a[2], w3 * s0a[3]); o0.z = cvtpk(w4 * s0b[0], w5 * s0b[1]); o0.w = cvtpk(w6 * s0b[2], w7 * s0b[3]);
        o1.x = cvtpk(w0 * s1a[0], w1 * s1a[1]); o1.y = cvtpk(w2 * s1a[2], w3 * s1a[3]); o1.z = cvtpk(w4 * s1b[0], w5 * s1b[1]); o1.w = cvtpk(w6 * s1b[2], w7 * s1b[3]);
        const int dst = map_up(n0 + n);
        *(u32x4*)(WT + (size_t)dst * K + k0 + 8 * c) = o0;
        *(u32x4*)(WT + (size_t)N * K + (size_t)dst * K + k0 + 8 * c) = o1; }
    LDS_WAIT(); asm volatile("" ::: "memory");
}

constexpr int I_IN = (DM / 64) * (NIN / 32), I_OUT = (DM / 64) * (DM / 32), I_POOL = (256 / 64) * (256 / 32), I_UP = (DM / 64) * (NUP / 32), I_DN = (DFF / 64) * (DM / 32);
constexpr int IT_OUT = I_IN, IT_POOL = IT_OUT + I_OUT, IT_UP = IT_POOL + 4 * I_POOL, IT_DN = IT_UP + 2 * I_UP, IT_END = IT_DN + 2 * I_DN;
#ifndef PH_MASK
#define PH_MASK 0xFFFF
#endif
#define PHM(x) (((PH_MASK) >> (x)) & 1)
enum Phase { PH_MOD = 0, PH_PREP, PH_INPROJ, PH_ATTN, PH_OUTPROJ, PH_UP0, PH_DOWN0, PH_POOLG, PH_UP1, PH_DOWN1, PH_COUNT };

__global__ void __launch_bounds__(NTHREADS, 2) fwd_kernel(Args args) {
    __shared__ __attribute__((aligned(16))) unsigned char lds_raw[LDS_BYTES];
    LAS unsigned char* lds = (LAS unsigned char*)lds_raw;
    LAS unsigned char* xlds = lds + XCH_OFF;
    volatile LAS unsigned* MISC = (volatile LAS unsigned*)(lds + MISC_OFF);
    const int G = args.grid, bid = blockIdx.x;
    const int vcu = (G % 8 == 0) ? (bid % 8) * (G / 8) + bid / 8 : bid;
    const int wave_s = __builtin_amdgcn_readfirstlane((int)threadIdx.x >> 6);
#define TID_NOW() ({ int l_; asm volatile("v_mbcnt_lo_u32_b32 %0, -1, 0\n\tv_mbcnt_hi_u32_b32 %0, -1, %0" : "=v"(l_)); wave_s * 64 + l_; })
    for (int u = TID_NOW(); u < 64; u += NTHREADS) MISC[u] = 0u;
    __syncthreads();
    const int lo = args.ph_lo, hi = args.ph_hi;
    const bool use_bar = (hi - lo) > 1;
    XcdBarrier bar; bar.bar = (unsigned*)(args.ws + WS_CTL) + 4096; bar.x = 0; bar.G = (unsigned)G; bar.st = MISC + 8;
    if (use_bar) bar = xcd_barrier_post((unsigned*)(args.ws + WS_CTL) + 4096, MISC + 8, (unsigned)G, TID_NOW() == 0);

#define TRANSPOSE_IT(it_) do { int r_ = (it_); \
        if (r_ < IT_OUT) { transpose_item_in(kp->w_in, Win_t, kp->mix_norm, modf + DM, scr, r_, lane); } \
        else if (r_ < IT_POOL) { transpose_item<0>(kp->w_out, DM, DM, Wout_t, scr, r_ - IT_OUT, lane); } \
        else if (r_ < IT_UP) { r_ -= IT_POOL; const int gi_ = r_ / I_POOL; transpose_item<0>(kp->pool_w + (size_t)gi_ * 65536, 256, 256, Wpool_t + (size_t)gi_ * 65536, scr, r_ % I_POOL, lane); } \
        else if (r_ < IT_DN) { r_ -= IT_UP; const int l_ = r_ / I_UP; transpose_item_up(kp->w_up + (size_t)l_ * DM * NUP, Wup_t + (size_t)l_ * 2 * NUP * DM, kp->ffn_norm + l_ * DM, \
                modf + (size_t)(l_ * 3) * NMOD + 4 * DM, modf + (size_t)(l_ * 3 + 1) * NMOD + 4 * DM, scr, r_ % I_UP, lane); } \
        else { r_ -= IT_DN; const int l_ = r_ / I_DN; transpose_item<0>(kp->w_down + (size_t)l_ * DFF * DM, DFF, DM, Wdn_t + (size_t)l_ * DM * DFF, scr, r_ % I_DN, lane); } } while (0)
#define BIAS_UP_CHUNK(l_, chunk_) do { LAS float* vecs_ = (LAS float*)lds; LAS float* red_ = (LAS float*)(lds + 16384); const int col0_ = (chunk_) * 64; \
        { float tv_[4]; _Pragma("unroll") for (int q_ = 0; q_ < 4; ++q_) { const int i_ = tid + q_ * NTHREADS, v_ = i_ >> 10, k_ = i_ & 1023; tv_[q_] = modf[((l_) * 3 + v_) * NMOD + 3 * DM + k_]; } \
          asm volatile("" ::: "memory"); _Pragma("unroll") for (int q_ = 0; q_ < 4; ++q_) vecs_[tid + q_ * NTHREADS] = tv_[q_]; } \
        LDS_WAIT(); __syncthreads(); \
        const float r_ = gemv64<2>(kp->w_up + (size_t)(l_) * DM * NUP, NUP, col0_, vecs_, red_, tid); \
        if (tid < 128) bias_up[((l_) * 2 + (tid >> 6)) * NUP + map_up(col0_ + (tid & 63))] = r_; \
        __syncthreads(); } while (0)
    for (int pi = lo; pi < hi; ++pi) {
        const int pe = args.prog[pi], ph = pe & 255; const bool probe = (pe & 256) != 0; (void)probe;
        int tid = TID_NOW(); asm volatile("" : "+v"(tid));
        const KArgs* kp = (const KArgs*)__builtin_amdgcn_kernarg_segment_ptr(); asm volatile("" : "+s"(kp));
        unsigned char* ws = kp->ws;
#define LANE_VARS const int lane = tid & 63, wave = __builtin_amdgcn_readfirstlane(tid >> 6); const int gw = vcu * NWAVES + wave, NGW = G * NWAVES; (void)lane; (void)gw; (void)NGW;
        float* modf = (float*)(ws + WS_MODF);
        f32x2* tab = (f32x2*)(ws + WS_TAB);
        float* bias_in = (float*)(ws + WS_BIN);
        float* bias_up = (float*)(ws + WS_BUP);
        float* gperm = (float*)(ws + WS_GP);
        float* rstd0 = (float*)(ws + WS_RSTD0);
        float* halo = (float*)(ws + WS_HALO);
        bf16_t* Win_t = (bf16_t*)(ws + WS_WIN); bf16_t* Wout_t = (bf16_t*)(ws + WS_WOUT); bf16_t* Wpool_t = (bf16_t*)(ws + WS_WPOOL);
        bf16_t* Wup_t = (bf16_t*)(ws + WS_WUP); bf16_t* Wdn_t = (bf16_t*)(ws + WS_WDN);
        bf16_t* XB = (bf16_t*)(ws + WS_XB); bf16_t* Qb = (bf16_t*)(ws + WS_Q); bf16_t* KA = (bf16_t*)(ws + WS_KA); bf16_t* VA = (bf16_t*)(ws + WS_VA);
        bf16_t* BU = (bf16_t*)(ws + WS_BU); bf16_t* CC = (bf16_t*)(ws + WS_CC); bf16_t* Hb = (bf16_t*)(ws + WS_H); bf16_t* PL = (bf16_t*)(ws + WS_PL);
        if (PHM(0) && ph == PH_MOD) {
            LANE_VARS
            const int vs = (G == 256) ? ((vcu & 31) < 24 ? (vcu >> 5) * 24 + (vcu & 31) : 192 + (vcu >> 5) * 8 + ((vcu & 31) - 24)) : vcu;
            LAS float* vecs = (LAS float*)lds; LAS float* red = (LAS float*)(lds + 16384);
            { float tv[6];
#pragma unroll
              for (int q = 0; q < 6; ++q) { const int i = tid + q * NTHREADS, v = i >> 10, k = i & 1023; tv[q] = v < 2 ? kp->c[v * 1024 + k] : kp->c_ctx[k]; }
              asm volatile("" ::: "memory");
#pragma unroll
              for (int q = 0; q < 6; ++q) vecs[tid + q * NTHREADS] = silu_f(tv[q]); }
            LDS_WAIT(); __syncthreads();
            if (!(pe & 2048)) for (int chunk = vs; chunk < 2 * 96; chunk += G) { const int l = chunk / 96, col0 = (chunk % 96) * 64;
                const float r = gemv64<3>(kp->ada_w + (size_t)l * DM * NMOD, NMOD, col0, vecs, red, tid);
                if (tid < 192) modf[(l * 3 + (tid >> 6)) * NMOD + col0 + (tid & 63)] = r + kp->ada_b[l * NMOD + col0 + (tid & 63)]; }
            __syncthreads();
            const bool split0 = G > 192 + 32;
            if (!split0 || vs >= 192) {
                const int gwx = split0 ? (vs - 192) * NWAVES + wave : gw, ngwx = split0 ? (G - 192) * NWAVES : NGW;
                for (int i = gwx * 64 + lane; i < 192 * 32 + 256; i += ngwx * 64) {
                if (i < 192 * 32) { const int pos = (i >> 5) < 128 ? (i >> 5) : (i >> 5) - 128, f = i & 31;
                    const float inv = powf(10000.0f, -(float)(2 * f) / 64.0f); const float ang = (float)pos * inv;
                    tab[i] = (f32x2){cosf(ang), sinf(ang)};
                } else { const int j = i - 192 * 32, hq = j >> 7, dp = j & 127, p = dp >> 1, hf = dp & 1, a = p >> 5, fi = p & 31, d = a * 64 + hf * 32 + fi;
                    gperm[j] = hq == 0 ? kp->q_gain[d] : kp->k_gain[d]; }
                }
            }
            {
                constexpr int NITEM = MALL / 4;
                const int nlo = 192 * NWAVES, nhi_items = NITEM - nlo;
                int it0, itn, its;
                if (split0 && G == 256) { if (vs >= 192) { it0 = (vs - 192) * NWAVES + wave; itn = nhi_items; its = 64 * NWAVES; } else { it0 = nhi_items + vs * NWAVES + wave; itn = NITEM; its = nlo; } }
                else { it0 = gw; itn = NITEM; its = NGW; }
#define XP_LOAD(buf, item) do { const int r0_ = (item) * 4; const float* src_ = r0_ < MROWS ? kp->x + (size_t)r0_ * DM : kp->ctx + (size_t)(r0_ - MROWS) * DM; \
                    _Pragma("unroll") for (int q = 0; q < 4; ++q) _Pragma("unroll") for (int j = 0; j < 4; ++j) buf[q][j] = __builtin_nontemporal_load((const f32x4*)(src_ + (size_t)q * DM + 256 * j + 4 * lane)); } while (0)
#define XP_DONE(buf, item) do { const int r0_ = (item) * 4; float sq[4]; \
                    _Pragma("unroll") for (int q = 0; q < 4; ++q) { float s_ = 0.f; \
                        _Pragma("unroll") for (int j = 0; j < 4; ++j) s_ += (buf[q][j][0] * buf[q][j][0] + buf[q][j][1] * buf[q][j][1]) + (buf[q][j][2] * buf[q][j][2] + buf[q][j][3] * buf[q][j][3]); \
                        sq[q] = wave_sum(s_); } \
                    if (lane < 4) rstd0[r0_ + lane] = __builtin_amdgcn_rsqf((lane == 0 ? sq[0] : lane == 1 ? sq[1] : lane == 2 ? sq[2] : sq[3]) * (1.0f / DM) + EPS); \
                    _Pragma("unroll") for (int q = 0; q < 4; ++q) _Pragma("unroll") for (int j = 0; j < 4; ++j) { const int c = 256 * j + 4 * lane; const f32x4 z = buf[q][j]; \
                        u32x2 w; w.x = cvtpk(z[0], z[1]); w.y = cvtpk(z[2], z[3]); *(u32x2*)(XB + (size_t)(r0_ + q) * DM + c) = w; } } while (0)
                if (!(pe & 1024)) for (int r4 = it0; r4 < itn; r4 += 2 * its) {
                    f32x4 xa[4][4], xb2[4][4];
                    const bool hasb = r4 + its < itn; const int r4b = hasb ? r4 + its : r4;
                    XP_LOAD(xa, r4);
                    XP_LOAD(xb2, r4b);
                    asm volatile("" ::: "memory");
                    XP_DONE(xa, r4);
                    if (hasb) XP_DONE(xb2, r4b);
                }
#undef XP_LOAD
#undef XP_DONE
            }
        } else if (PHM(1) && ph == PH_PREP) {
            LANE_VARS
            const int vp = (G == 256) ? ((vcu & 31) < 5 ? (vcu >> 5) * 5 + (vcu & 31) : 40 + (vcu >> 5) * 27 + ((vcu & 31) - 5)) : vcu;
            {
                LAS float* vecs = (LAS float*)lds; LAS float* red = (LAS float*)(lds + 16384);
                for (int chunk = vp; chunk < 40; chunk += G) {
                    __syncthreads();
                    { float tv[6];
#pragma unroll
                      for (int q = 0; q < 6; ++q) { const int i = tid + q * NTHREADS, v = i >> 10, k = i & 1023; tv[q] = modf[(0 * 3 + v) * NMOD + k]; }
                      asm volatile("" ::: "memory");
#pragma unroll
                      for (int q = 0; q < 6; ++q) vecs[tid + q * NTHREADS] = tv[q]; }
                    LDS_WAIT(); __syncthreads();
                    const int col0 = chunk * 64;
                    const float r = gemv64<3>(kp->w_in, NIN, col0, vecs, red, tid);
                    if (tid < 192) bias_in[(tid >> 6) * NIN + map_in(col0 + (tid & 63))] = r;
                }
                __syncthreads();
            }
            const bool split1 = G > 40 + 64;
            const int gwy = split1 ? (vp - 40) * NWAVES + wave : gw, ngwy = split1 ? (G - 40) * NWAVES : NGW;
            if (!split1 || vp >= 40) {
                LAS float* scr = (LAS float*)(lds + wave * 16384);
                for (int it = gwy; it < I_IN; it += ngwy) { TRANSPOSE_IT(it); }
            }
        } else if (PHM(2) && ph == PH_INPROJ) {
            pg8::Gemm g{XB, DM, 0, Win_t, DM, DM, (size_t)NIN * DM * 2};
            pg8::InProjOrder S; S.init(G, bid);
            pg8::EpiInProj E{ws};
            pg8::gemm_phase(lds, xlds, g, S, E, tid);
            if (G == 256 && bid >= 132) {
                LANE_VARS
                const int share = bid - 132, nshare = 124;
                if (share < 88) BIAS_UP_CHUNK(0, share);
                LAS float* scr = (LAS float*)(lds + wave * 16384);
                for (int j = share * NWAVES + wave; j < I_OUT + I_UP; j += nshare * NWAVES) { const int it = j < I_OUT ? IT_OUT + j : IT_UP + (j - I_OUT); TRANSPOSE_IT(it); }
            } else if (G != 256) {
                LANE_VARS
                for (int ch = vcu; ch < 88; ch += G) BIAS_UP_CHUNK(0, ch);
                LAS float* scr = (LAS float*)(lds + wave * 16384);
                for (int j = gw; j < I_OUT + I_UP; j += NGW) { const int it = j < I_OUT ? IT_OUT + j : IT_UP + (j - I_OUT); TRANSPOSE_IT(it); }
            }
        } else if (PHM(3) && ph == PH_ATTN) {
            LANE_VARS
            for (int r8 = gw; r8 < MROWS / 8; r8 += NGW) {
                const int r0 = r8 * 8, c = lane * 8;
                f32x4 k0a = *(const f32x4*)(kp->conv_w + c), k0b = *(const f32x4*)(kp->conv_w + c + 4);
                f32x4 k1a = *(const f32x4*)(kp->conv_w + 512 + c), k1b = *(const f32x4*)(kp->conv_w + 512 + c + 4);
                f32x4 k2a = *(const f32x4*)(kp->conv_w + 1024 + c), k2b = *(const f32x4*)(kp->conv_w + 1024 + c + 4);
                const float kw0[8] = {k0a[0], k0a[1], k0a[2], k0a[3], k0b[0], k0b[1], k0b[2], k0b[3]};
                const float kw1[8] = {k1a[0], k1a[1], k1a[2], k1a[3], k1b[0], k1b[1], k1b[2], k1b[3]};
                const float kw2[8] = {k2a[0], k2a[1], k2a[2], k2a[3], k2b[0], k2b[1], k2b[2], k2b[3]};
                u32x4 uu[10], bbv[8];
#pragma unroll
                for (int i = 0; i < 10; ++i) { const int r = r0 - 1 + i;
                    const bool inb = (i == 0) ? ((r0 & (SEQ - 1)) != 0) : ((i == 9) ? (((r0 + 8) & (SEQ - 1)) != 0) : true);
                    const int rc = inb ? r : r0;
                    const u32x4 ld = __builtin_nontemporal_load((const u32x4*)(BU + (size_t)rc * DM + 512 + c));
                    uu[i] = inb ? ld : (u32x4){0u, 0u, 0u, 0u}; }
#pragma unroll
                for (int i = 0; i < 8; ++i) bbv[i] = __builtin_nontemporal_load((const u32x4*)(BU + (size_t)(r0 + i) * DM + c));
#pragma unroll
                for (int i = 0; i < 8; ++i) { const u32x4 up = uu[i], cu = uu[i + 1], dn = uu[i + 2], bb = bbv[i];
                    u32x4 o;
#pragma unroll
                    for (int q = 0; q < 4; ++q) {
                        const float y0 = bflo(bb[q]) * (kw0[2 * q] * bflo(up[q]) + kw1[2 * q] * bflo(cu[q]) + kw2[2 * q] * bflo(dn[q]));
                        const float y1 = bfhi(bb[q]) * (kw0[2 * q + 1] * bfhi(up[q]) + kw1[2 * q + 1] * bfhi(cu[q]) + kw2[2 * q + 1] * bfhi(dn[q]));
                        o[q] = cvtpk(y0, y1); }
                    *(u32x4*)(CC + (size_t)(r0 + i) * DM + 512 + c) = o; }
            }
            __syncthreads();
            for (int unit = vcu; unit < 256; unit += G) {
                const int combo = unit >> 6, within = unit & 63, b = combo >> 1, kvh = combo & 1, h = kvh * 2 + (within >> 5), qb = within & 31;
                const size_t qrow = (size_t)b * SEQ + qb * 256;
                attn::attn_dense_body((const attn::bf16*)Qb + qrow * 512 + h * 128, (const attn::bf16*)KA + (size_t)b * SKV * 256 + kvh * 128,
                                      (const attn::bf16*)VA + (size_t)b * SKV * 256 + kvh * 128, (attn::bf16*)CC + qrow * DM + h * 128, SKV, (char*)lds_raw, tid);
                __syncthreads();
            }
        } else if (PHM(4) && (ph == PH_OUTPROJ || ph == PH_DOWN0 || ph == PH_POOLG || ph == PH_DOWN1)) {
            const int k = ph == PH_OUTPROJ ? 0 : (ph == PH_DOWN0 ? 1 : (ph == PH_POOLG ? 2 : 3));
            const size_t a_off = k == 0 ? WS_CC : (k == 2 ? WS_PL : WS_H);
            const size_t b_off = k == 0 ? WS_WOUT : (k == 1 ? WS_WDN : (k == 2 ? WS_WPOOL : WS_WDN + (size_t)DM * DFF * 2));
            const int lda = (k == 0 || k == 2) ? DM : DFF, ldb = k == 0 ? DM : (k == 2 ? 256 : DFF), acol = k == 2 ? 256 : 0;
            pg8::Gemm g{(const bf16_t*)(ws + a_off), lda, acol, (const bf16_t*)(ws + b_off), ldb, ldb, 0};
            pg8::EpiResid E{ws, kp, k, probe ? 1 : 0};
            pg8::StaticOrder S; S.init(MROWS, DM, G, bid);
            { pg8::Unit u0; if (S.next(0, u0)) {
                const int pm = u0.pm;
                if (k == 1 || k == 3) {
                    const float* cw = kp->fconv_w + (size_t)(k == 3 ? 1 : 0) * 3 * DFF;
                    constexpr int NIT = (DFF + NTHREADS - 1) / NTHREADS;
                    f32x2 P[NIT], val[NIT], nb[NIT], wv[NIT];
#pragma unroll
                    for (int q = 0; q < NIT; ++q) { const int i_ = tid + q * NTHREADS, i = i_ < DFF ? i_ : DFF - 1;
                        const int edge = i >= DFF / 2 ? 1 : 0, ch = 2 * (i - edge * (DFF / 2)), pn_ = ch >> 7, cc = ch & 127;
                        const float* hp = halo + ((size_t)(pm * 22 + pn_) * 6 + edge * 3) * 128 + cc;
                        P[q] = *(const f32x2*)hp; val[q] = *(const f32x2*)(hp + 128);
                        const bool nbv = edge == 0 ? ((pm & 31) != 0) : ((pm & 31) != 31);
                        const int pmn = nbv ? (edge == 0 ? pm - 1 : pm + 1) : pm;
                        const f32x2 nbl = *(const f32x2*)(halo + ((size_t)(pmn * 22 + pn_) * 6 + (edge == 0 ? 5 : 2)) * 128 + cc);
                        nb[q] = nbv ? nbl : (f32x2){0.f, 0.f};
                        wv[q] = *(const f32x2*)(cw + (edge == 0 ? 0 : 2) * DFF + ch); }
#pragma unroll
                    for (int q = 0; q < NIT; ++q) { const int i = tid + q * NTHREADS;
                        if (i < DFF) { const int edge = i >= DFF / 2 ? 1 : 0, ch = 2 * (i - edge * (DFF / 2));
                            const float h0 = silu_f(P[q].x + wv[q].x * nb[q].x) * val[q].x, h1 = silu_f(P[q].y + wv[q].y * nb[q].y) * val[q].y;
                            *(unsigned*)(Hb + ((size_t)pm * 256 + (edge ? 255 : 0)) * DFF + ch) = cvtpk(h0, h1); } }
                } else if (k == 2) {
                    LANE_VARS
                    const bf16_t* xr = (const bf16_t*)(ws + WS_XB); const float* ssq = (const float*)(ws + WS_SSQ + SSQ_BYTES);
                    const int b = pm >> 5, gi = u0.pn, t0 = (pm & 31) * 256 + wave * 32, c = gi * 256 + lane * 4;
                    const f32x4 nv = *(const f32x4*)(kp->mix_norm + DM + c) * (1.0f + *(const f32x4*)(modf + (3 + b) * NMOD + DM + c));
                    float rs_l = 0.f;
                    { const int t = t0 - 8 + lane; if (lane < 48 && t >= 0 && t < SEQ) { const f32x4* sp = (const f32x4*)(ssq + ((size_t)b * SEQ + t) * 16); const f32x4 s0 = sp[0], s1 = sp[1], s2 = sp[2], s3 = sp[3];
                        const float tot = ((s0[0] + s0[1]) + (s0[2] + s0[3])) + ((s1[0] + s1[1]) + (s1[2] + s1[3])) + ((s2[0] + s2[1]) + (s2[2] + s2[3])) + ((s3[0] + s3[1]) + (s3[2] + s3[3]));
                        rs_l = __builtin_amdgcn_rsqf(tot * (1.0f / DM) + EPS); } }
                    const bf16_t* xb = xr + (size_t)b * SEQ * DM + c;
                    const int tile0 = (pm & 31) * 256;
                    const int pmp = tile0 > 0 ? pm - 1 : pm, pmn = tile0 < SEQ - 256 ? pm + 1 : pm;
                    const bf16_t* xe_prev = (const bf16_t*)(ws + WS_XE) + (size_t)(pmp * 4 + gi) * 16 * 256 + lane * 4;
                    const bf16_t* xe_next = (const bf16_t*)(ws + WS_XE) + (size_t)(pmn * 4 + gi) * 16 * 256 + lane * 4;
                    bf16_t* dst = PL + (size_t)b * SEQ * DM + c;
                    if (gi == 0) pool_rows32<1>(xb, xe_prev, xe_next, tile0, t0, rs_l, nv, dst);
                    else if (gi == 1) pool_rows32<2>(xb, xe_prev, xe_next, tile0, t0, rs_l, nv, dst);
                    else if (gi == 2) pool_rows32<4>(xb, xe_prev, xe_next, tile0, t0, rs_l, nv, dst);
                    else pool_rows32<8>(xb, xe_prev, xe_next, tile0, t0, rs_l, nv, dst);
                }
                VM_WAIT(); __syncthreads();
            } }
            pg8::gemm_phase(lds, xlds, g, S, E, tid);
        } else if (PHM(5) && (ph == PH_UP0 || ph == PH_UP1)) {
            const int l = ph == PH_UP0 ? 0 : 1;
            pg8::Gemm g{(const bf16_t*)(ws + WS_XB), DM, 0, Wup_t + (size_t)l * 2 * NUP * DM, DM, DM, (size_t)NUP * DM * 2};
            pg8::EpiFfnUp E{ws, kp, l, (pe & 512) ? 1 : 0};
            pg8::StaticOrder S; S.init(MROWS, NUP, G, bid);
            if (tid == 0) *(volatile LAS int*)(xlds + 4096 + 1024) = -1;
            LDS_WAIT(); __syncthreads();
#if defined(PROBE_PHASE)
            pg8::gemm_phase(lds, xlds, g, S, E, tid, (pe >> 12) & 3);
#else
            pg8::gemm_phase(lds, xlds, g, S, E, tid);
#endif
            if (l == 0) {
                const bool std_grid = (G == 256);
                if (!std_grid || bid >= 128) {
                    LANE_VARS
                    const int share = std_grid ? bid - 128 : vcu, nshare = std_grid ? 128 : G;
                    for (int ch = share; ch < 88; ch += nshare) BIAS_UP_CHUNK(1, ch);
                    LAS float* scr = (LAS float*)(lds + wave * 16384);
                    constexpr int NJ = 4 * I_POOL + I_UP + I_DN;
                    for (int j = share * NWAVES + wave; j < NJ; j += nshare * NWAVES) {
                        const int it = j < 4 * I_POOL ? IT_POOL + j : (j < 4 * I_POOL + I_UP ? IT_UP + I_UP + (j - 4 * I_POOL) : IT_DN + (j - 4 * I_POOL - I_UP));
                        TRANSPOSE_IT(it); }
                }
            } else {
                const bool std_grid = (G == 256);
                if (!std_grid || bid >= 128) {
                    LANE_VARS
                    const int share = std_grid ? bid - 128 : vcu, nshare = std_grid ? 128 : G;
                    LAS float* scr = (LAS float*)(lds + wave * 16384);
                    for (int j = share * NWAVES + wave; j < I_DN; j += nshare * NWAVES) { const int it = IT_DN + I_DN + j; TRANSPOSE_IT(it); }
                }
            }
        }
        if (use_bar && pi + 1 < hi) xcd_barrier(bar, TID_NOW() == 0);
    }
}


extern "C" void kernel_launch(void* const* d_in, const int* in_sizes, int n_in, void* d_out, int out_size, void* d_ws, size_t ws_size, hipStream_t stream) {
    static int grid = 0;
    if (grid == 0) {
        if (n_in != 19 || in_sizes[0] != MROWS * DM || out_size != MROWS * DM || ws_size < WS_TOP) {
            fprintf(stderr, "kernel_launch: unexpected shapes: n_in %d in0 %d out %d ws %zu (need %zu)\n", n_in, n_in > 0 ? in_sizes[0] : -1, out_size, ws_size, (size_t)WS_TOP); grid = -1; return; }
        int dev = 0, cus = 0;
        if (hipGetDevice(&dev) != hipSuccess || hipDeviceGetAttribute(&cus, hipDeviceAttributeMultiprocessorCount, dev) != hipSuccess) { grid = -1; return; }
        int per_cu = 0;
        if (hipOccupancyMaxActiveBlocksPerMultiprocessor(&per_cu, (const void*)fwd_kernel, NTHREADS, 0) != hipSuccess || per_cu < 1) fprintf(stderr, "kernel_launch: occupancy query says %d\n", per_cu);
        (void)hipGetLastError();
        grid = cus;
    }
    if (grid < 0) return;
    (void)hipMemsetAsync((char*)d_ws + WS_CTL, 0, CTL_BYTES, stream);
    Args a{};
    const float** ap = (const float**)&a;
    for (int i = 0; i < 19; ++i) ap[i] = (const float*)d_in[i];
    a.out = (float*)d_out; a.ws = (unsigned char*)d_ws; a.grid = grid;
    constexpr int NL = MK_N_LAUNCHES;
    int np = 0;
    for (int p = 0; p < (int)PH_COUNT; ++p) {
#if defined(PROBE_PHASE)
        if (p == PROBE_PHASE) a.prog[np++] = p | 256 | PROBE_FLAGS;
#endif
        a.prog[np++] = p;
    }
    for (int li = 0; li < NL; ++li) {
        a.ph_lo = (NL == 1) ? 0 : li; a.ph_hi = (NL == 1) ? np : li + 1;
        hipLaunchKernelGGL(fwd_kernel, dim3(grid), dim3(NTHREADS), 0, stream, a);
        const hipError_t le = hipPeekAtLastError();
        if (le != hipSuccess) { fprintf(stderr, "kernel_launch: launch %d failed: %s\n", li, hipGetErrorName(le)); break; }
    }
}
```

Before: 1.045 ms.

## Rework attention pipeline with async LDS loads, folded softmax scale, and epilogue tweaks

Attention KV staging moves from register-staged loads to global_load_lds DMA into a 4-deep LDS ring, with a merged per-tile iteration and different wave-group ordering of the sync. The softmax scale and log2e are folded into Q at projection time, and the running max is fed as the MFMA accumulator init so the subtraction comes for free. Separately, the epilogue stores change from write-through to plain stores, the residual epilogue uses permuted 16-byte accesses, the acquire fence becomes buffer_inv, the work split in one phase changes, and the memset shrinks to only the barrier words. Several of these bundled changes carry correctness risk, e.g. the altered nhi_items split, the smaller control memset, and the PERM flag.

```diff
diff --git a/kernel.hip b/kernel.hip
--- a/kernel.hip
+++ b/kernel.hip
@@ -266,7 +266,8 @@
                         if (fq == 0) X[(ai * 128 + wr * 64 + m * 16 + fr) * 8 + bj * 4 + wc] = s; }
             EPI_BAR();
             const float* gp = gperm + (pn == 2 ? 128 : 0) + c8;
-            const f32x4 g0 = *(const f32x4*)(gp), g1 = *(const f32x4*)(gp + 4);
+            const float qs = pn < 2 ? 0.088388347648318440f * 1.4426950408889634f : 1.0f;
+            const f32x4 g0 = *(const f32x4*)(gp) * qs, g1 = *(const f32x4*)(gp + 4) * qs;
             f32x4 cr[2][2];
 #define ROPE_LOAD(g_) do { const int rt_ = ((g_) >> 2) * 128 + wr * 64 + ((g_) & 3) * 16 + fr, t_ = (pm * 256 + rt_) & (SEQ - 1); const int base_ = (wc >= 2) ? (128 * 32 + (t_ & 63) * 32) : ((t_ >> 6) * 32); \
                 const f32x2* tp_ = tab + base_ + (wc & 1) * 16 + fq * 4; cr[(g_) & 1][0] = *(const f32x4*)(tp_); cr[(g_) & 1][1] = *(const f32x4*)(tp_ + 2); } while (0)
@@ -287,9 +288,9 @@
                         f32x4 ra = {a[0] * c0[0] - a[1] * c0[1], a[1] * c0[0] + a[0] * c0[1], a[2] * c0[2] - a[3] * c0[3], a[3] * c0[2] + a[2] * c0[3]};
                         f32x4 rb = {b[0] * c1[0] - b[1] * c1[1], b[1] * c1[0] + b[0] * c1[1], b[2] * c1[2] - b[3] * c1[3], b[3] * c1[2] + b[2] * c1[3]};
                         u32x4 w; w.x = cvtpk(ra[0], ra[1]); w.y = cvtpk(ra[2], ra[3]); w.z = cvtpk(rb[0], rb[1]); w.w = cvtpk(rb[2], rb[3]);
-                        if (pn < 2) st16_wt(Q + (size_t)row * 512 + pn * 256 + bj * 128 + c8, w);
+                        if (pn < 2) *(u32x4*)(Q + (size_t)row * 512 + pn * 256 + bj * 128 + c8) = w;
                         else { const size_t krow = pm < 64 ? (size_t)(pm >> 5) * SKV + CTXL + (row & (SEQ - 1)) : (size_t)(pm - 64) * SKV + rt;
-                            st16_wt(KA + krow * 256 + bj * 128 + c8, w); }
+                            *(u32x4*)(KA + krow * 256 + bj * 128 + c8) = w; }
                     }
                     asm volatile("" ::: "memory");
                 }
@@ -303,7 +304,7 @@
 #pragma unroll
                     for (int bj = 0; bj < 2; ++bj) { const f32x4 a = acc[ai][bj][m][0], b = acc[ai][bj][m][1];
                         u32x4 w; w.x = cvtpk(a[0], a[1]); w.y = cvtpk(a[2], a[3]); w.z = cvtpk(b[0], b[1]); w.w = cvtpk(b[2], b[3]);
-                        st16_wt(VA + krow * 256 + bj * 128 + c8, w); } }
+                        *(u32x4*)(VA + krow * 256 + bj * 128 + c8) = w; } }
         } else if (pn <= 5) {
 #pragma unroll
             for (int ai = 0; ai < 2; ++ai)
@@ -312,7 +313,7 @@
 #pragma unroll
                     for (int bj = 0; bj < 2; ++bj) { const f32x4 a = acc[ai][bj][m][0], b = acc[ai][bj][m][1];
                         u32x4 w; w.x = cvtpk(a[0], a[1]); w.y = cvtpk(a[2], a[3]); w.z = cvtpk(b[0], b[1]); w.w = cvtpk(b[2], b[3]);
-                        st16_wt(BU + row * DM + (pn - 4) * 256 + bj * 128 + c8, w); } }
+                        *(u32x4*)(BU + row * DM + (pn - 4) * 256 + bj * 128 + c8) = w; } }
         } else {
 #pragma unroll
             for (int ai = 0; ai < 2; ++ai)
@@ -320,13 +321,13 @@
                 for (int m = 0; m < 4; ++m) { const size_t row = (size_t)pm * 256 + ai * 128 + wr * 64 + m * 16 + fr;
                     const f32x4 a = acc[ai][0][m][0] * acc[ai][1][m][0], b = acc[ai][0][m][1] * acc[ai][1][m][1];
                     u32x4 w; w.x = cvtpk(a[0], a[1]); w.y = cvtpk(a[2], a[3]); w.z = cvtpk(b[0], b[1]); w.w = cvtpk(b[2], b[3]);
-                    st16_wt(BU + row * DM + 512 + (pn - 6) * 128 + c8, w); }
+                    *(u32x4*)(BU + row * DM + 512 + (pn - 6) * 128 + c8) = w; }
         }
     }
 };
 
 struct EpiResid {
-    static constexpr bool PERM = false;
+    static constexpr bool PERM = true;
     unsigned char* wsb; const KArgs* kpb; int k, probe;
     template <int RIN, int OUTF>
     __device__ __forceinline__ void body(f32x4 (&acc)[2][2][4][2], const Unit& u, int wr, int wc, int fr, int fq, GAS unsigned char* ws, const KArgs* kp) const {
@@ -340,7 +341,7 @@
         const int has_next = (OUTF || probe) ? 0 : 1;
         float* ssq = (float*)(ws + WS_SSQ + (size_t)(k == 3 ? 0 : k) * SSQ_BYTES);
         const int pm = u.pm, pn = u.pn, b = pm >> 5;
-        const int col0 = pn * 256 + wc * 32 + 4 * fq;
+        const int c8 = wc * 32 + fq * 8, col0 = pn * 256 + c8;
         float ssum[8];
 #pragma unroll
         for (int gi = 0; gi < 8; ++gi) ssum[gi] = 0.f;
@@ -349,7 +350,7 @@
 #pragma unroll
         for (int bj = 0; bj < 2; ++bj)
 #pragma unroll
-            for (int n = 0; n < 2; ++n) { const int c = col0 + bj * 128 + n * 16; gva[bj][n] = *(const f32x4*)(gate + b * gstride + c); gsa[bj][n] = *(const f32x4*)(gsp + c); }
+            for (int n = 0; n < 2; ++n) { const int c = col0 + bj * 128 + n * 4; gva[bj][n] = *(const f32x4*)(gate + b * gstride + c); gsa[bj][n] = *(const f32x4*)(gsp + c); }
         asm volatile("" ::: "memory");
 #pragma unroll
         for (int bj = 0; bj < 2; ++bj)
@@ -358,11 +359,9 @@
 #pragma unroll
         for (int bj = 0; bj < 2; ++bj) {
             f32x4 gv[2]; gv[0] = gva[bj][0]; gv[1] = gva[bj][1];
-            typedef typename std::conditional<RIN == 0, f32x4, u32x2>::type rin_t;
-            rin_t rb[4][2];
+            u32x4 rb[4];
 #define RES_LOAD(g_) do { int fr_o = fr; asm volatile("" : "+v"(fr_o)); const size_t rw_ = (size_t)pm * 256 + ((g_) >> 2) * 128 + wr * 64 + ((g_) & 3) * 16 + fr_o;       \
-            _Pragma("unroll") for (int n = 0; n < 2; ++n) { const size_t o_ = rw_ * DM + col0 + bj * 128 + n * 16; \
-                if constexpr (RIN == 0) rb[(g_) & 3][n] = *(const f32x4*)(resid32 + o_); else rb[(g_) & 3][n] = *(const u32x2*)(xb + o_); } } while (0)
+            rb[(g_) & 3] = *(const u32x4*)(xb + rw_ * DM + col0 + bj * 128); } while (0)
             RES_LOAD(0); RES_LOAD(1); RES_LOAD(2);
 #pragma unroll
             for (int gi = 0; gi < 8; ++gi) {
@@ -370,17 +369,16 @@
                 int fr_s = fr; asm volatile("" : "+v"(fr_s));
                 const size_t row = (size_t)pm * 256 + ai * 128 + wr * 64 + m * 16 + fr_s;
                 if (gi + 3 < 8) RES_LOAD(gi + 3);
-#pragma unroll
-                for (int n = 0; n < 2; ++n) { const size_t off = row * DM + col0 + bj * 128 + n * 16;
-                    f32x4 r;
-                    if constexpr (RIN == 0) r = rb[gi & 3][n]; else { const u32x2 rw = rb[gi & 3][n]; r[0] = bflo(rw.x); r[1] = bfhi(rw.x); r[2] = bflo(rw.y); r[3] = bfhi(rw.y); }
-                    const f32x4 o = r + gv[n] * acc[ai][bj][m][n];
-                    if constexpr (OUTF) __builtin_nontemporal_store(o, (f32x4*)(xout + off));
-                    else { u32x2 w_; w_.x = cvtpk(o[0], o[1]); w_.y = cvtpk(o[2], o[3]);
-                        if (k == 1) *(u32x2*)(outb + off) = w_; else __builtin_nontemporal_store(w_, (u32x2*)(outb + off));
-                        if (k == 1 && ((gi == 0 && wr == 0 && fr < 8) || (gi == 7 && wr == 1 && fr >= 8)))
-                            *(u32x2*)((bf16_t*)(ws + WS_XE) + ((size_t)(pm * 4 + pn) * 16 + fr) * 256 + wc * 32 + 4 * fq + bj * 128 + n * 16) = w_; }
-                    if (has_next) { ssum[gi] += (o[0] * o[0] + o[1] * o[1]) + (o[2] * o[2] + o[3] * o[3]); asm volatile("" : "+v"(ssum[gi])); } }
+                const size_t off = row * DM + col0 + bj * 128;
+                const u32x4 rw = rb[gi & 3];
+                const f32x4 r0 = {bflo(rw.x), bfhi(rw.x), bflo(rw.y), bfhi(rw.y)}, r1 = {bflo(rw.z), bfhi(rw.z), bflo(rw.w), bfhi(rw.w)};
+                const f32x4 o0 = r0 + gv[0] * acc[ai][bj][m][0], o1 = r1 + gv[1] * acc[ai][bj][m][1];
+                if constexpr (OUTF) { __builtin_nontemporal_store(o0, (f32x4*)(xout + off)); __builtin_nontemporal_store(o1, (f32x4*)(xout + off + 4)); }
+                else { u32x4 w_; w_.x = cvtpk(o0[0], o0[1]); w_.y = cvtpk(o0[2], o0[3]); w_.z = cvtpk(o1[0], o1[1]); w_.w = cvtpk(o1[2], o1[3]);
+                    if (k == 1) *(u32x4*)(outb + off) = w_; else __builtin_nontemporal_store(w_, (u32x4*)(outb + off));
+                    if (k == 1 && ((gi == 0 && wr == 0 && fr < 8) || (gi == 7 && wr == 1 && fr >= 8)))
+                        *(u32x4*)((bf16_t*)(ws + WS_XE) + ((size_t)(pm * 4 + pn) * 16 + fr) * 256 + c8 + bj * 128) = w_; }
+                if (has_next) { ssum[gi] += ((o0[0] * o0[0] + o0[1] * o0[1]) + (o0[2] * o0[2] + o0[3] * o0[3])) + ((o1[0] * o1[0] + o1[1] * o1[1]) + (o1[2] * o1[2] + o1[3] * o1[3])); asm volatile("" : "+v"(ssum[gi])); }
             }
 #undef RES_LOAD
         }
@@ -404,8 +402,8 @@
     const int o = __float_as_int(old), s = __float_as_int(src); int r;
     if (ctrl_sel == 0) r = __builtin_amdgcn_update_dpp(o, s, 0x111, 0xF, 0xF, false);
     else if (ctrl_sel == 1) r = __builtin_amdgcn_update_dpp(o, s, 0x101, 0xF, 0xF, false);
-    else if (ctrl_sel == 2) r = __builtin_amdgcn_update_dpp(o, s, 0x121, 0xF, 0xF, false);
-    else r = __builtin_amdgcn_update_dpp(o, s, 0x12F, 0xF, 0xF, false);
+    else if (ctrl_sel == 2) r = __builtin_amdgcn_mov_dpp(s, 0x121, 0xF, 0xF, false);
+    else r = __builtin_amdgcn_mov_dpp(s, 0x12F, 0xF, 0xF, false);
     return __int_as_float(r);
 }
 struct EpiFfnUp {
@@ -525,15 +523,16 @@
 __device__ __forceinline__ unsigned cvtpk_a(float lo, float hi) { unsigned r; asm volatile("v_cvt_pk_bf16_f32 %0, %1, %2" : "=v"(r) : "v"(lo), "v"(hi)); return r; }
 __device__ __forceinline__ bf16x8 ld8(const bf16* p) { return *reinterpret_cast<const bf16x8*>(p); }
 
-__device__ __forceinline__ void partialSM(f32x16& p0, f32x16& p1, float& m_reg, float& mn, float& alpha) {
-  constexpr float C = SCALE * 1.4426950408889634f;
+template <bool FIRST>
+__device__ __forceinline__ void partialSM(f32x16& p0, f32x16& p1, float& m_reg, f32x16& negm, float& alpha) {
+  constexpr float THRL = THR * 1.4426950408889634f;
   float pmax = p0[0]; for (int r = 1; r < 16; ++r) pmax = fmaxf(pmax, p0[r]); for (int r = 0; r < 16; ++r) pmax = fmaxf(pmax, p1[r]);
   { auto rr = __builtin_amdgcn_permlane32_swap(__float_as_uint(pmax), __float_as_uint(pmax), false, false);
     pmax = fmaxf(__uint_as_float(rr[0]), __uint_as_float(rr[1])); }
-  if (__builtin_expect(__all(pmax - m_reg <= THR / SCALE), 1)) { mn = m_reg; alpha = 1.f; }
-  else { mn = fmaxf(m_reg, pmax); alpha = __builtin_amdgcn_exp2f((m_reg - mn) * C); m_reg = mn; }
-  float mnC = -mn * C;
-  for (int r = 0; r < 16; ++r) p0[r] = fmaf(p0[r], C, mnC); for (int r = 0; r < 16; ++r) p1[r] = fmaf(p1[r], C, mnC);
+  if (!FIRST && __builtin_expect(__all(pmax <= THRL), 1)) { alpha = 1.f; }
+  else { const float d = FIRST ? pmax : fmaxf(pmax, 0.f); alpha = FIRST ? 1.f : __builtin_amdgcn_exp2f(-d); m_reg += d;
+    for (int r = 0; r < 16; ++r) p0[r] -= d; for (int r = 0; r < 16; ++r) p1[r] -= d;
+    for (int r = 0; r < 16; ++r) negm[r] = -m_reg; }
   for (int r = 0; r < 16; ++r) p0[r] = __builtin_amdgcn_exp2f(p0[r]);
 }
 __device__ __forceinline__ void finishSM(f32x16& p0, f32x16& p1, float alpha, float& l_reg, bf16x8& pa0, bf16x8& pa1, bf16x8& pa2, bf16x8& pa3) {
@@ -549,13 +548,12 @@
   PK4(p0, 0, pa0); PK4(p0, 8, pa1); PK4(p1, 0, pa2); PK4(p1, 8, pa3);
 #undef PK4
 }
-__device__ __forceinline__ void qkt(f32x16& p0, f32x16& p1, const bf16* Ks, const bf16x8* qr, int r32, int hi) {
-  p0 = f32x16{}; p1 = f32x16{};
+__device__ __forceinline__ void qkt(f32x16& p0, f32x16& p1, const bf16* Ks, const bf16x8* qr, int r32, int hi, const f32x16& negm) {
   for (int d0 = 0; d0 < 8; ++d0) { int cb = (d0 * 16 + hi * 8) * 2;
     bf16x8 b0 = *reinterpret_cast<const bf16x8*>((const char*)Ks + KSWZ(r32, cb));
     bf16x8 b1 = *reinterpret_cast<const bf16x8*>((const char*)Ks + KSWZ(32 + r32, cb));
-    p0 = __builtin_amdgcn_mfma_f32_32x32x16_bf16(b0, qr[d0], p0, 0, 0, 0);
-    p1 = __builtin_amdgcn_mfma_f32_32x32x16_bf16(b1, qr[d0], p1, 0, 0, 0); }
+    p0 = __builtin_amdgcn_mfma_f32_32x32x16_bf16(b0, qr[d0], d0 == 0 ? negm : p0, 0, 0, 0);
+    p1 = __builtin_amdgcn_mfma_f32_32x32x16_bf16(b1, qr[d0], d0 == 0 ? negm : p1, 0, 0, 0); }
 }
 __device__ __forceinline__ int v_st(int k, int c) { const int kk = (k & ~0xC) | ((k & 4) << 1) | ((k & 8) >> 1); return ((kk >> 3) * 4 + (c >> 5)) * 512 + ((kk & 7) * 32 + (c & 31)) * 2; }
 __device__ __forceinline__ int v_rd_base(int lane) { return ((lane & 3) << 3) | (((lane >> 2) & 3) << 6) | (((lane >> 4) & 1) << 5) | (((lane >> 5) & 1) << 8); }
@@ -578,54 +576,54 @@
   pv_one<0>(o[0], vb, pa0, pa1, pa2, pa3); pv_one<1>(o[1], vb, pa0, pa1, pa2, pa3); pv_one<2>(o[2], vb, pa0, pa1, pa2, pa3); pv_one<3>(o[3], vb, pa0, pa1, pa2, pa3);
 }
 
-__device__ __forceinline__ void attn_dense_body(const bf16* Qb, const bf16* Kh, const bf16* Vh, bf16* Ob, int seq, char* lds, const int tid) {
-  const int wid = tid >> 6, lane = tid & 63, r32 = lane & 31, hi = lane >> 5;
-  bf16* V_lds = (bf16*)lds; bf16* K_lds = (bf16*)(lds + 2 * SHM_V);
-  float* ws = (float*)(lds + 2 * SHM_V + 2 * SHM_K) + wid * 64; float* li_l = ws; float* al_l = ws + 32;
-  float m_reg = -1e30f, l_reg = 0; f32x16 o[4] = {}; bf16x8 qr[8];
+__device__ __forceinline__ void attn_dense_body(const bf16* Qb, const bf16* Kh, const bf16* Vh, bf16* Ob, int seq, char* lds, LAS unsigned char* ldsl, const int tid) {
+  const int lane = tid & 63, r32 = lane & 31, hi = lane >> 5;
+  const int widu = __builtin_amdgcn_readfirstlane(tid >> 6), wid = widu;
+  constexpr int NBUF = 4;
+  bf16* V_lds = (bf16*)lds; bf16* K_lds = (bf16*)(lds + NBUF * SHM_V);
+  float* ws = (float*)(lds + NBUF * SHM_V + NBUF * SHM_K) + widu * 64; float* li_l = ws; float* al_l = ws + 32;
+  float m_reg = 0.f, l_reg = 0; f32x16 o[4] = {}; bf16x8 qr[8]; f32x16 negm = {};
   const bf16* Qw = Qb + (long)(wid * QBLK + r32) * LDQ + hi * 8;
 #pragma unroll
   for (int d0 = 0; d0 < 8; ++d0) qr[d0] = ld8(Qw + d0 * 16);
-  const int sr = tid >> 4, sc = (tid & 15) * 8, vst0 = v_st(sr, sc), vst1 = v_st(32 + sr, sc);
   const int vb0 = (int)(uintptr_t)V_lds + v_rd_base(lane);
-  struct { bf16x8 vs0, vs1, ks0, ks1; } sr_[2];
-  const unsigned lo0 = (unsigned)((sr * LDK + sc) * 2), lo1 = lo0 + (unsigned)(32 * LDK * 2);
-#define SLOAD(i, k0) do { const char* vt_ = (const char*)Vh + (size_t)(k0) * (LDK * 2); const char* kt_ = (const char*)Kh + (size_t)(k0) * (LDK * 2); \
-    sr_[i].vs0 = *(const bf16x8*)(vt_ + lo0); sr_[i].vs1 = *(const bf16x8*)(vt_ + lo1); \
-    sr_[i].ks0 = *(const bf16x8*)(kt_ + lo0); sr_[i].ks1 = *(const bf16x8*)(kt_ + lo1); } while (0)
-#define SWRITE(b, i) do { *(bf16x8*)((char*)V_lds + (b) * SHM_V + vst0) = sr_[i].vs0;          \
-    *(bf16x8*)((char*)V_lds + (b) * SHM_V + vst1) = sr_[i].vs1; int kc = sc * 2;               \
-    *(bf16x8*)((char*)K_lds + (b) * SHM_K + KSWZ(sr, kc)) = sr_[i].ks0;                       \
-    *(bf16x8*)((char*)K_lds + (b) * SHM_K + KSWZ(32 + sr, kc)) = sr_[i].ks1; } while (0)
-#define SWAIT() asm volatile("s_waitcnt vmcnt(4)" ::: "memory")
+  unsigned kso0, vso0;
+  { const int P = (2 * widu) * 1024 + 16 * lane;
+    { const int row = P >> 8, cbs = P & 255, cb = cbs ^ ((row & 7) << 4); kso0 = (unsigned)(row * (LDK * 2) + cb); }
+    { const int blk = P >> 9, wb = P & 511, kk = (blk >> 2) * 8 + (wb >> 6), c = (blk & 3) * 32 + ((wb & 63) >> 1);
+      const int k = (kk & ~0xC) | ((kk & 4) << 1) | ((kk & 8) >> 1); vso0 = (unsigned)(k * (LDK * 2) + c * 2); } }
+  asm volatile("" : "+v"(kso0), "+v"(vso0));
+#define TDMA_(t_, isk_) do { const int b_ = (t_) & (NBUF - 1); const char* st_ = (const char*)((isk_) ? Kh : Vh) + (size_t)(t_) * (KVBLK * LDK * 2); \
+    _Pragma("unroll") for (int i_ = 0; i_ < 2; ++i_) { const unsigned so_ = (isk_) ? (i_ ? (kso0 ^ 64u) + 4u * (LDK * 2) : kso0) : (i_ ? vso0 + 128u : vso0); \
+      __builtin_amdgcn_global_load_lds((const unsigned*)(st_ + so_), (LAS unsigned*)(ldsl + ((isk_) ? NBUF * SHM_V + b_ * SHM_K : b_ * SHM_V) + (2 * widu + i_) * 1024), 16, 0, 0); } } while (0)
+#define TDMAK(t_) TDMA_(t_, 1)
+#define TDMAV(t_) TDMA_(t_, 0)
+#define TWAIT0() asm volatile("s_waitcnt vmcnt(0)" ::: "memory")
+#define TBAR() do { asm volatile("s_waitcnt lgkmcnt(0)" ::: "memory"); __builtin_amdgcn_s_barrier(); asm volatile("" ::: "memory"); } while (0)
+#define KBUF(t_) ((bf16*)((char*)K_lds + ((t_) & (NBUF - 1)) * SHM_K))
+#define VBUF(t_) (vb0 + ((t_) & (NBUF - 1)) * (int)SHM_V)
 #define RESC(a) do { if (__any((a) < 1.f)) { if (hi == 0) al_l[r32] = (a); asm volatile("s_waitcnt lgkmcnt(0)" ::: "memory"); \
     for (int d = 0; d < 4; ++d) for (int r = 0; r < 16; ++r) o[d][r] *= al_l[crow(r, hi)]; } } while (0)
-  f32x16 pA0, pA1, pB0, pB1; float mnA, mnB, alA, alB; bf16x8 pa0, pa1, pa2, pa3; const int NT = seq / KVBLK;
-  constexpr int SE = 0, SO = 1;
-  SLOAD(SE, 0); asm volatile("s_waitcnt vmcnt(0)" ::: "memory"); SWRITE(0, SE); __syncthreads();
-  qkt(pA0, pA1, K_lds, qr, r32, hi); partialSM(pA0, pA1, m_reg, mnA, alA);
-  SLOAD(SO, KVBLK); if (2 < NT) SLOAD(SE, 2 * KVBLK);
-  SWAIT(); SWRITE(1, SO); __syncthreads();
-  for (int j = 1; j + 1 < NT; j += 2) {
-    SBAR(); qkt(pB0, pB1, (bf16*)((char*)K_lds + SHM_K), qr, r32, hi);
-    finishSM(pA0, pA1, alA, l_reg, pa0, pa1, pa2, pa3); SBAR();
-    SLOAD(SO, (j + 2) * KVBLK); SBAR();
-    pv_d0(o, vb0, pa0, pa1, pa2, pa3); partialSM(pB0, pB1, m_reg, mnB, alB);
-    __syncthreads(); SWAIT(); SWRITE(0, SE);
-    RESC(alB); __syncthreads();
-    SBAR(); qkt(pA0, pA1, K_lds, qr, r32, hi);
-    finishSM(pB0, pB1, alB, l_reg, pa0, pa1, pa2, pa3); SBAR();
-    if (j + 3 < NT) SLOAD(SE, (j + 3) * KVBLK); SBAR();
-    pv_d0(o, vb0 + (int)SHM_V, pa0, pa1, pa2, pa3); partialSM(pA0, pA1, m_reg, mnA, alA);
-    __syncthreads(); SWAIT(); SWRITE(1, SO);
-    RESC(alA); __syncthreads();
+#define TSYNC(b_) do { TWAIT0(); TBAR(); if ((b_) + 3 < NT) TDMAK((b_) + 3); if ((b_) + 2 < NT) TDMAV((b_) + 2); } while (0)
+#define TITER(t_, c0, c1, alc, p0, p1, alp, FIRST_) do { \
+    SBAR(); qkt(c0, c1, KBUF(t_), qr, r32, hi, negm); \
+    if (hB) TSYNC(t_); \
+    if (!(FIRST_)) { finishSM(p0, p1, alp, l_reg, pa0, pa1, pa2, pa3); SBAR(); pv_d0(o, VBUF((t_) - 1), pa0, pa1, pa2, pa3); } \
+    partialSM<FIRST_>(c0, c1, m_reg, negm, alc); RESC(alc); \
+    if (!hB) TSYNC(t_); } while (0)
+  f32x16 pA0, pA1, pB0, pB1; float alA = 1.f, alB = 1.f; bf16x8 pa0, pa1, pa2, pa3; const int NT = seq / KVBLK;
+  const bool hB = widu >= 4;
+  TDMAK(0); TDMAK(1); TDMAV(0);
+  TWAIT0(); TBAR();
+  TDMAK(2); TDMAV(1);
+  TITER(0, pA0, pA1, alA, pB0, pB1, alB, true);
+  TITER(1, pB0, pB1, alB, pA0, pA1, alA, false);
+  for (int t = 2; t < NT; t += 2) {
+    TITER(t, pA0, pA1, alA, pB0, pB1, alB, false);
+    TITER(t + 1, pB0, pB1, alB, pA0, pA1, alA, false);
   }
-  SBAR(); qkt(pB0, pB1, (bf16*)((char*)K_lds + SHM_K), qr, r32, hi);
-  finishSM(pA0, pA1, alA, l_reg, pa0, pa1, pa2, pa3); SBAR();
-  pv_d0(o, vb0, pa0, pa1, pa2, pa3); partialSM(pB0, pB1, m_reg, mnB, alB);
-  __syncthreads(); RESC(alB);
   finishSM(pB0, pB1, alB, l_reg, pa0, pa1, pa2, pa3); SBAR();
-  pv_d0(o, vb0 + (int)SHM_V, pa0, pa1, pa2, pa3);
+  pv_d0(o, VBUF(NT - 1), pa0, pa1, pa2, pa3);
   if (hi == 0) li_l[r32] = l_reg; asm volatile("s_waitcnt lgkmcnt(0)" ::: "memory");
   float rli[16];
 #pragma unroll
@@ -636,9 +634,15 @@
     for (int r = 0; r < 16; ++r) { const int orow = (r & 3) + 8 * (r >> 2);
 #pragma unroll
       for (int d0 = 0; d0 < 4; ++d0) Ow[orow * LDO + d0 * 32] = __float2bfloat16(o[d0][r] * rli[r]); } }
-#undef SLOAD
-#undef SWRITE
-#undef SWAIT
+#undef TDMA_
+#undef TDMAK
+#undef TDMAV
+#undef TSYNC
+#undef TITER
+#undef TWAIT0
+#undef TBAR
+#undef KBUF
+#undef VBUF
 #undef RESC
 }
 #undef KSWZ
@@ -698,7 +702,7 @@
             asm volatile("s_waitcnt vmcnt(0)" ::: "memory");
         } else {
             XB_SPIN(xb_ld(&bar[XB_XGEN(b.x)]) == gen, bar);
-            __builtin_amdgcn_fence(__ATOMIC_ACQUIRE, "agent");
+            asm volatile("buffer_inv sc0" ::: "memory");
             asm volatile("s_waitcnt vmcnt(0)" ::: "memory");
         }
     }
@@ -917,7 +921,7 @@
             }
             {
                 constexpr int NITEM = MALL / 4;
-                const int nlo = 192 * NWAVES, nhi_items = NITEM - nlo;
+                const int nlo = 192 * NWAVES, nhi_items = NITEM - 2 * nlo;
                 int it0, itn, its;
                 if (split0 && G == 256) { if (vs >= 192) { it0 = (vs - 192) * NWAVES + wave; itn = nhi_items; its = 64 * NWAVES; } else { it0 = nhi_items + vs * NWAVES + wave; itn = NITEM; its = nlo; } }
                 else { it0 = gw; itn = NITEM; its = NGW; }
@@ -1019,7 +1023,7 @@
                 const int combo = unit >> 6, within = unit & 63, b = combo >> 1, kvh = combo & 1, h = kvh * 2 + (within >> 5), qb = within & 31;
                 const size_t qrow = (size_t)b * SEQ + qb * 256;
                 attn::attn_dense_body((const attn::bf16*)Qb + qrow * 512 + h * 128, (const attn::bf16*)KA + (size_t)b * SKV * 256 + kvh * 128,
-                                      (const attn::bf16*)VA + (size_t)b * SKV * 256 + kvh * 128, (attn::bf16*)CC + qrow * DM + h * 128, SKV, (char*)lds_raw, tid);
+                                      (const attn::bf16*)VA + (size_t)b * SKV * 256 + kvh * 128, (attn::bf16*)CC + qrow * DM + h * 128, SKV, (char*)lds_raw, lds, tid);
                 __syncthreads();
             }
         } else if (PHM(4) && (ph == PH_OUTPROJ || ph == PH_DOWN0 || ph == PH_POOLG || ph == PH_DOWN1)) {
@@ -1126,7 +1130,7 @@
         grid = cus;
     }
     if (grid < 0) return;
-    (void)hipMemsetAsync((char*)d_ws + WS_CTL, 0, CTL_BYTES, stream);
+    (void)hipMemsetAsync((char*)d_ws + WS_CTL + 4096 * 4, 0, XCD_BAR_WORDS * 4, stream);
     Args a{};
     const float** ap = (const float**)&a;
     for (int i = 0; i < 19; ++i) ap[i] = (const float*)d_in[i];
```

New measurement: 981.7 us. 1.06x faster.
